# Performance work log

Measured on AMD Instinct MI355X. Metric: run time of the kernel, lower is better.

The kernel has to match this reference:

```python
import jax
import jax.numpy as jnp
from jax import lax
import numpy as np


D_MODEL = 2048
BATCH = 4
SEQ = 8192
DEPTH = 4

GRID_W = 64
CTX_LEN = 256
D_FF = 4 * D_MODEL
ROPE_BASE = 10000.0
NORM_EPS = 1e-6
Q_BLOCK = 128

MLA_HEADS = 4
MLA_Q_RANK = 512
MLA_KV_RANK = 256
MLA_NOPE = 128
MLA_ROPE = 64
MLA_V = 128

SWA_HEADS = 16
SWA_KV_HEADS = 2
SWA_HEAD_DIM = 64
WINDOW = 128
SWA_BLOCK = 128

MLSTM_HEADS = 4
MLSTM_QK = 64
MLSTM_V = 128
MLSTM_CHUNK = 64

D_MIX = MLA_HEADS * MLA_V + SWA_HEADS * SWA_HEAD_DIM + MLSTM_HEADS * MLSTM_V
IN_WIDTHS = (MLA_Q_RANK, MLA_KV_RANK, MLA_ROPE,
             SWA_HEADS * SWA_HEAD_DIM, SWA_KV_HEADS * SWA_HEAD_DIM, SWA_KV_HEADS * SWA_HEAD_DIM,
             MLSTM_HEADS * MLSTM_QK, MLSTM_HEADS * MLSTM_QK, MLSTM_HEADS * MLSTM_V,
             4 * MLSTM_HEADS, MLSTM_HEADS * MLSTM_V)
D_IN = sum(IN_WIDTHS)


F32 = jnp.float32


def rmsnorm(x, g):
    xf = x.astype(F32)
    y = xf * lax.rsqrt(jnp.mean(xf * xf, axis=-1, keepdims=True) + NORM_EPS)
    return y.astype(x.dtype) * g


def modulate_norm(x, g, shift, scale):
    return rmsnorm(x, g) * (1 + scale) + shift


def split_in(z):
    offs = [int(o) for o in np.cumsum(IN_WIDTHS)[:-1]]
    return jnp.split(z, offs, axis=-1)


def rope_tables(row, col, dim):
    half = dim // 2
    inv = ROPE_BASE ** (-jnp.arange(0, half, 2, dtype=F32) / half)
    ar = row[:, None].astype(F32) * inv
    ac = col[:, None].astype(F32) * inv
    ang = jnp.concatenate([ar, ar, ac, ac], axis=-1)
    return jnp.cos(ang), jnp.sin(ang)


def apply_rope(x, cos, sin):
    x1, x2, x3, x4 = jnp.split(x, 4, axis=-1)
    rot = jnp.concatenate([-x2, x1, -x4, x3], axis=-1)
    return x * cos[:, None].astype(x.dtype) + rot * sin[:, None].astype(x.dtype)


def softmax_with_sink(logits, sink):
    sink = jnp.broadcast_to(sink, logits.shape[:-1] + (1,))
    return jax.nn.softmax(jnp.concatenate([sink, logits], axis=-1), axis=-1)[..., 1:]


def mla_qkv(zq, zkv, zr, g_q, w_uq, g_kv, w_ukv, rope):
    B, T, _ = zq.shape
    q = (rmsnorm(zq, g_q) @ w_uq).reshape(B, T, MLA_HEADS, MLA_NOPE + MLA_ROPE)
    q_nope, q_rope = q[..., :MLA_NOPE], q[..., MLA_NOPE:]
    kv = (rmsnorm(zkv, g_kv) @ w_ukv).reshape(B, T, MLA_HEADS, MLA_NOPE + MLA_V)
    k_nope, v = kv[..., :MLA_NOPE], kv[..., MLA_NOPE:]
    k_rope = zr[:, :, None, :]
    if rope is not None:
        cos, sin = rope
        q_rope = apply_rope(q_rope, cos, sin)
        k_rope = apply_rope(k_rope, cos, sin)
    return q_nope, q_rope, k_nope, k_rope, v


def mla_attend(q_nope, q_rope, k_nope, k_rope, v):
    B, T, H, _ = q_nope.shape
    nb = T // Q_BLOCK
    scale = (MLA_NOPE + MLA_ROPE) ** -0.5
    kr = k_rope[:, :, 0]

    def blk(args):
        qn, qr = args
        s = jnp.einsum('bqhd,bkhd->bhqk', qn, k_nope) + jnp.einsum('bqhd,bkd->bhqk', qr, kr)
        p = jax.nn.softmax(s.astype(F32) * scale, axis=-1).astype(v.dtype)
        return jnp.einsum('bhqk,bkhd->bqhd', p, v)

    qn_b = q_nope.reshape(B, nb, Q_BLOCK, H, MLA_NOPE).swapaxes(0, 1)
    qr_b = q_rope.reshape(B, nb, Q_BLOCK, H, MLA_ROPE).swapaxes(0, 1)
    out = lax.map(blk, (qn_b, qr_b))
    return out.swapaxes(0, 1).reshape(B, T, H * MLA_V)


def gqa_sink_dense(q, k, v, sink):
    B, T, Hq, d = q.shape
    G = k.shape[2]
    R = Hq // G
    qg = q.reshape(B, T, G, R, d)
    s = jnp.einsum('bqgrd,bkgd->bgrqk', qg, k).astype(F32) * (d ** -0.5)
    p = softmax_with_sink(s, sink.reshape(G, R)[None, :, :, None, None].astype(F32)).astype(v.dtype)
    return jnp.einsum('bgrqk,bkgd->bqgrd', p, v).reshape(B, T, Hq * d)


def swa_latent(q, k, v, kc, vc, sink):
    B, S, Hq, d = q.shape
    G = SWA_KV_HEADS
    R = Hq // G
    Lc = kc.shape[1]
    nb = S // SWA_BLOCK
    span = SWA_BLOCK + 2 * WINDOW
    pad = ((0, 0), (WINDOW, WINDOW), (0, 0), (0, 0))
    kp = jnp.pad(k, pad)
    vp = jnp.pad(v, pad)
    qb = q.reshape(B, nb, SWA_BLOCK, G, R, d).swapaxes(0, 1)
    qi = jnp.arange(SWA_BLOCK)[:, None]
    ki = jnp.arange(span)[None, :]
    rel = ki - WINDOW - qi
    scale = d ** -0.5
    sink_b = sink.reshape(G, R)[None, :, :, None, None].astype(F32)

    def blk(args):
        j, qj = args
        kj = lax.dynamic_slice_in_dim(kp, j * SWA_BLOCK, span, axis=1)
        vj = lax.dynamic_slice_in_dim(vp, j * SWA_BLOCK, span, axis=1)
        u = j * SWA_BLOCK - WINDOW + ki
        valid = (jnp.abs(rel) <= WINDOW) & (u >= 0) & (u < S)
        s_loc = jnp.einsum('bqgrd,bkgd->bgrqk', qj, kj).astype(F32) * scale
        s_loc = jnp.where(valid, s_loc, -jnp.inf)
        s_ctx = jnp.einsum('bqgrd,bkgd->bgrqk', qj, kc).astype(F32) * scale
        p = softmax_with_sink(jnp.concatenate([s_ctx, s_loc], axis=-1), sink_b).astype(v.dtype)
        return (jnp.einsum('bgrqk,bkgd->bqgrd', p[..., :Lc], vc)
                + jnp.einsum('bgrqk,bkgd->bqgrd', p[..., Lc:], vj))

    out = lax.map(blk, (jnp.arange(nb), qb))
    return out.swapaxes(0, 1).reshape(B, S, Hq * d)


def mlstm_heads(zq, zk, zv, zg, gate_bias):
    B, T, _ = zq.shape
    q = zq.reshape(B, T, MLSTM_HEADS, MLSTM_QK).transpose(0, 2, 1, 3).astype(F32) * (MLSTM_QK ** -0.5)
    k = zk.reshape(B, T, MLSTM_HEADS, MLSTM_QK).transpose(0, 2, 1, 3).astype(F32)
    v = zv.reshape(B, T, MLSTM_HEADS, MLSTM_V).transpose(0, 2, 1, 3).astype(F32)
    g = (zg.reshape(B, T, 4, MLSTM_HEADS).astype(F32) + gate_bias.astype(F32)).transpose(2, 0, 3, 1)
    return q, k, v, g


def mlstm_zero_state(B):
    return (jnp.zeros((B, MLSTM_HEADS, MLSTM_QK, MLSTM_V), F32),
            jnp.zeros((B, MLSTM_HEADS, MLSTM_QK), F32),
            jnp.zeros((B, MLSTM_HEADS), F32))


def mlstm_chunkwise(q, k, v, i_pre, f_pre, state):
    B, H, T, dk = q.shape
    dv = v.shape[-1]
    L = MLSTM_CHUNK
    N = T // L
    qc = q.reshape(B, H, N, L, dk)
    kc = k.reshape(B, H, N, L, dk)
    vc = v.reshape(B, H, N, L, dv)
    ig = i_pre.reshape(B, H, N, L)
    b = jnp.cumsum(jax.nn.log_sigmoid(f_pre).reshape(B, H, N, L), axis=-1)
    g = b[..., -1]
    a = g[..., None] - b + ig
    a_max = jnp.max(a, axis=-1)
    w = jnp.exp(a - a_max[..., None])
    dC = jnp.einsum('bhnl,bhnld,bhnle->bhnde', w, kc, vc)
    dn = jnp.einsum('bhnl,bhnld->bhnd', w, kc)

    def step(carry, inp):
        C, n, m = carry
        g_c, am_c, dC_c, dn_c = inp
        m_new = jnp.maximum(g_c + m, am_c)
        decay = jnp.exp(g_c + m - m_new)
        grow = jnp.exp(am_c - m_new)
        C_new = decay[..., None, None] * C + grow[..., None, None] * dC_c
        n_new = decay[..., None] * n + grow[..., None] * dn_c
        return (C_new, n_new, m_new), (C, n, m)

    to_t = lambda t: jnp.moveaxis(t, 2, 0)
    final, (C_in, n_in, m_in) = lax.scan(step, state, (to_t(g), to_t(a_max), to_t(dC), to_t(dn)))
    C_in = jnp.moveaxis(C_in, 0, 2)
    n_in = jnp.moveaxis(n_in, 0, 2)
    m_in = jnp.moveaxis(m_in, 0, 2)
    causal = jnp.tril(jnp.ones((L, L), dtype=bool))
    d_log = jnp.where(causal, b[..., :, None] - b[..., None, :] + ig[..., None, :], -jnp.inf)
    inter_log = b + m_in[..., None]
    m_t = jnp.maximum(inter_log, jnp.max(d_log, axis=-1))
    s = jnp.einsum('bhnld,bhnsd->bhnls', qc, kc) * jnp.exp(d_log - m_t[..., None])
    inter_w = jnp.exp(inter_log - m_t)
    num = (jnp.einsum('bhnls,bhnse->bhnle', s, vc)
           + inter_w[..., None] * jnp.einsum('bhnld,bhnde->bhnle', qc, C_in))
    den = jnp.sum(s, axis=-1) + inter_w * jnp.einsum('bhnld,bhnd->bhnl', qc, n_in)
    h = num / jnp.maximum(jnp.abs(den), jnp.exp(-m_t))[..., None]
    return h.reshape(B, H, T, dv), final


def mlstm_bidir(q, k, v, g, init_f, init_b):
    h_f, st_f = mlstm_chunkwise(q, k, v, g[0], g[1], init_f)
    fl = lambda t: jnp.flip(t, axis=2)
    h_b, st_b = mlstm_chunkwise(fl(q), fl(k), fl(v), jnp.flip(g[2], axis=-1), jnp.flip(g[3], axis=-1), init_b)
    return h_f + fl(h_b), st_f, st_b


def mlstm_out(hm, zo, g_h, dtype):
    B, H, T, dv = hm.shape
    hn = rmsnorm(hm.transpose(0, 2, 1, 3), g_h.astype(F32))
    return (hn.reshape(B, T, H * dv) * jax.nn.sigmoid(zo.astype(F32))).astype(dtype)


def token_mixers(h, hc, w_in, mla_g_q, mla_w_uq, mla_g_kv, mla_w_ukv, swa_sink,
                 mlstm_gate_bias, mlstm_g_h, rope_mla, rope_swa, need_ctx):
    B = h.shape[0]
    z = split_in(h @ w_in)
    zc = split_in(hc @ w_in)

    qn, qr, kn, kr, vv = mla_qkv(z[0], z[1], z[2], mla_g_q, mla_w_uq, mla_g_kv, mla_w_ukv, rope_mla)
    qnc, qrc, knc, krc, vvc = mla_qkv(zc[0], zc[1], zc[2], mla_g_q, mla_w_uq, mla_g_kv, mla_w_ukv, None)
    y_mla = mla_attend(qn, qr, jnp.concatenate([knc, kn], axis=1),
                       jnp.concatenate([krc, kr], axis=1), jnp.concatenate([vvc, vv], axis=1))

    heads = lambda t, n: t.reshape(t.shape[0], t.shape[1], n, SWA_HEAD_DIM)
    cos_s, sin_s = rope_swa
    qs = apply_rope(heads(z[3], SWA_HEADS), cos_s, sin_s)
    ks = apply_rope(heads(z[4], SWA_KV_HEADS), cos_s, sin_s)
    vs = heads(z[5], SWA_KV_HEADS)
    qsc, ksc, vsc = heads(zc[3], SWA_HEADS), heads(zc[4], SWA_KV_HEADS), heads(zc[5], SWA_KV_HEADS)
    y_swa = swa_latent(qs, ks, vs, ksc, vsc, swa_sink)

    qm, km, vm, gm = mlstm_heads(z[6], z[7], z[8], z[9], mlstm_gate_bias)
    qmc, kmc, vmc, gmc = mlstm_heads(zc[6], zc[7], zc[8], zc[9], mlstm_gate_bias)
    zero = mlstm_zero_state(B)
    hmc, st_f, st_b = mlstm_bidir(qmc, kmc, vmc, gmc, zero, zero)
    hm, _, _ = mlstm_bidir(qm, km, vm, gm, st_f, st_b)
    y_mlstm = mlstm_out(hm, z[10], mlstm_g_h, h.dtype)

    y = jnp.concatenate([y_mla, y_swa, y_mlstm], axis=-1)
    if need_ctx:
        yc = jnp.concatenate([mla_attend(qnc, qrc, knc, krc, vvc),
                              gqa_sink_dense(qsc, ksc, vsc, swa_sink),
                              mlstm_out(hmc, zc[10], mlstm_g_h, hc.dtype)], axis=-1)
    else:
        yc = None
    return y, yc


def squared_relu_mlp(h, w1, w2):
    return jnp.square(jax.nn.relu(h @ w1)) @ w2


def setup_inputs(seed: int = 0) -> dict:
    key = jax.random.key(seed)
    ks = jax.random.split(key, 24)
    nrm = lambda k, shape, s: jax.random.normal(k, shape, F32) * s
    L, D = DEPTH, D_MODEL
    f_sel = jnp.array([0.0, 1.0, 0.0, 1.0], F32)[None, :, None]
    gate_bias = nrm(ks[14], (L, 4, MLSTM_HEADS), 0.1) + f_sel * jax.random.uniform(
        ks[15], (L, 4, MLSTM_HEADS), F32, minval=3.0, maxval=6.0)
    return {
        'x': nrm(ks[0], (BATCH, SEQ, D), 1.0),
        'c': nrm(ks[1], (BATCH, D), 1.0),
        'ctx': nrm(ks[2], (BATCH, CTX_LEN, D), 1.0),
        'c_ctx': nrm(ks[3], (D,), 1.0),
        'w_mod': nrm(ks[4], (L, D, 6 * D), 0.5 * D ** -0.5),
        'b_mod': nrm(ks[5], (L, 6 * D), 0.01),
        'g_norm1': 1.0 + nrm(ks[6], (L, D), 0.02),
        'g_norm2': 1.0 + nrm(ks[7], (L, D), 0.02),
        'w_in': nrm(ks[8], (L, D, D_IN), D ** -0.5),
        'mla_g_q': 1.0 + nrm(ks[9], (L, MLA_Q_RANK), 0.02),
        'mla_w_uq': nrm(ks[10], (L, MLA_Q_RANK, MLA_HEADS * (MLA_NOPE + MLA_ROPE)), MLA_Q_RANK ** -0.5),
        'mla_g_kv': 1.0 + nrm(ks[11], (L, MLA_KV_RANK), 0.02),
        'mla_w_ukv': nrm(ks[12], (L, MLA_KV_RANK, MLA_HEADS * (MLA_NOPE + MLA_V)), MLA_KV_RANK ** -0.5),
        'swa_sink': nrm(ks[13], (L, SWA_HEADS), 0.5),
        'mlstm_gate_bias': gate_bias,
        'mlstm_g_h': 1.0 + nrm(ks[16], (L, MLSTM_HEADS, MLSTM_V), 0.02),
        'w_out': nrm(ks[17], (L, D_MIX, D), D_MIX ** -0.5),
        'w_ff1': nrm(ks[18], (L, D, D_FF), D ** -0.5),
        'w_ff2': nrm(ks[19], (L, D_FF, D), D_FF ** -0.5),
        'g_final': 1.0 + nrm(ks[20], (D,), 0.02),
    }


def reference(x, c, ctx, c_ctx, w_mod, b_mod, g_norm1, g_norm2, w_in, mla_g_q, mla_w_uq,
              mla_g_kv, mla_w_ukv, swa_sink, mlstm_gate_bias, mlstm_g_h, w_out, w_ff1, w_ff2, g_final):
    B, S, D = x.shape
    rows = S // GRID_W
    row = jnp.repeat(jnp.arange(rows), GRID_W)
    col = jnp.tile(jnp.arange(GRID_W), rows)
    rope_mla = rope_tables(row, col, MLA_ROPE)
    rope_swa = rope_tables(row, col, SWA_HEAD_DIM)
    silu_c = jax.nn.silu(c)
    silu_cc = jax.nn.silu(c_ctx)
    xc = ctx
    for l in range(DEPTH):
        need_ctx = l < DEPTH - 1
        mod = silu_c @ w_mod[l] + b_mod[l]
        modc = silu_cc @ w_mod[l] + b_mod[l]
        sh1, sc1, gt1, sh2, sc2, gt2 = [m[:, None, :] for m in jnp.split(mod, 6, axis=-1)]
        sh1c, sc1c, gt1c, sh2c, sc2c, gt2c = jnp.split(modc, 6, axis=-1)
        h = modulate_norm(x, g_norm1[l], sh1, sc1)
        hc = modulate_norm(xc, g_norm1[l], sh1c, sc1c)
        y, yc = token_mixers(h, hc, w_in[l], mla_g_q[l], mla_w_uq[l], mla_g_kv[l], mla_w_ukv[l],
                             swa_sink[l], mlstm_gate_bias[l], mlstm_g_h[l], rope_mla, rope_swa, need_ctx)
        x = x + gt1 * (y @ w_out[l])
        x = x + gt2 * squared_relu_mlp(modulate_norm(x, g_norm2[l], sh2, sc2), w_ff1[l], w_ff2[l])
        if need_ctx:
            xc = xc + gt1c * (yc @ w_out[l])
            xc = xc + gt2c * squared_relu_mlp(modulate_norm(xc, g_norm2[l], sh2c, sc2c), w_ff1[l], w_ff2[l])
    return rmsnorm(x, g_final)
```

## Files before the change

kernel.hip:

```cpp
#include <hip/hip_runtime.h>
#include <cstdio>
#include <cstdint>
#include <cmath>


namespace pg8 {
#define PG8_LAS __attribute__((address_space(3)))
typedef unsigned short bf16_t;
typedef short bf16x8 __attribute__((ext_vector_type(8)));
typedef float f32x4 __attribute__((ext_vector_type(4)));
typedef unsigned u32x4 __attribute__((ext_vector_type(4)));
constexpr int BM = 256, BK = 64, HALF = 128, HTB = HALF * BK * 2  , STAGE_BYTES = 8 * HTB, NXCD = 8, WGM = 8;

__host__ __device__ __forceinline__ int lds_byte(int r, int c) { const int st = (r >> 4) * 2 + (c >> 5), rr = r & 15, cc = c & 31, ob = rr * 64 + cc * 2; return st * 1024 + (ob ^ (((ob >> 9) & 1) << 5)); }
__host__ __device__ __forceinline__ void stage_rc(int b, int& R, int& C) { const int st = b / 1024, sb = b % 1024, swz = sb ^ (((sb >> 9) & 1) << 5); R = (st >> 1) * 16 + swz / 64; C = (st & 1) * 32 + (swz % 64) / 2; }
__host__ __device__ __forceinline__ int perm32(int rho) { const int n = rho >> 4, i = rho & 15; return 8 * (i >> 2) + 4 * n + (i & 3); }

struct Unit { int pm, pn, k0, nt; };
struct Gemm { const bf16_t* A; const bf16_t* Bt; int M, N, K; };

struct StaticOrder {
    int nM, nN, nwg, G, c, fullnt;
    __host__ __device__ void init(int M, int N, int K, int G_, int c_) { nM = M / BM; nN = N / BM; nwg = nM * nN; G = G_; c = c_; fullnt = K / BK; }
    __host__ __device__ bool next(int i, Unit& u) const {
        const long L = (long)i * G + c; if (L >= nwg) return false;
        int wgid = (int)L; { const int q = nwg / NXCD, r = nwg % NXCD, xcd = wgid % NXCD, off = wgid / NXCD; wgid = (xcd < r ? xcd * (q + 1) : r * (q + 1) + (xcd - r) * q) + off; }
        const int nig = WGM * nN, gid = wgid / nig, fm = gid * WGM, gsz = (nM - fm) < WGM ? (nM - fm) : WGM;
        u.pm = fm + ((wgid % nig) % gsz); u.pn = (wgid % nig) / gsz; u.k0 = 0; u.nt = fullnt; return true;
    }
    __device__ __forceinline__ void a_ready(const Unit&) const {}
    __device__ __forceinline__ void done(const Unit&) const {}
};

struct LatentOrder {
    StaticOrder so; int nN, mode;
    __host__ __device__ void init(int N, int K, int G_, int c_, int mode_) { so.init(128 * BM, N, K, G_, c_); nN = N / BM; mode = mode_; }
    __host__ __device__ bool next(int i, Unit& u) const {
        if (so.next(i, u)) { u.pm = u.pm + u.pm / 32 + 1; return true; }
        const long L = (long)i * so.G + so.c - so.nwg;
        if (mode == 1) { if (L >= 4 * nN) return false; u.pm = 33 * (int)(L / nN); u.pn = (int)(L % nN); u.k0 = 0; u.nt = so.fullnt; return true; }
        if (mode == 2) { if (L >= 32 * nN) return false; const int tile = (int)(L >> 3), ks = (int)(L & 7); u.pm = 33 * (tile / nN); u.pn = tile % nN; u.nt = so.fullnt >> 3; u.k0 = ks * u.nt; return true; }
        return false;
    }
    __device__ __forceinline__ void a_ready(const Unit&) const {}
    __device__ __forceinline__ void done(const Unit&) const {}
};

__device__ __forceinline__ unsigned cvt_pk_bf16(float lo, float hi) { unsigned r; asm volatile("v_cvt_pk_bf16_f32 %0, %1, %2" : "=v"(r) : "v"(lo), "v"(hi)); return r; }
typedef float f32x2 __attribute__((ext_vector_type(2)));

typedef float f32x2v __attribute__((ext_vector_type(2))); typedef __bf16 bf16x2v __attribute__((ext_vector_type(2)));
__device__ __forceinline__ unsigned pkbf(float lo, float hi) { f32x2v v = {lo, hi}; bf16x2v b = __builtin_convertvector(v, bf16x2v); return __builtin_bit_cast(unsigned, b); }

template <int ACT, bool GATES, bool NORMED> struct EpiBf16 {
    static constexpr bool PERM = true, AFTER_DRAIN = false;
    bf16_t* O; int ldc; float* gates; const unsigned long long* rowss; const long long* bias; int ldb;
    __device__ __forceinline__ void operator()(const f32x4 (&acc)[2][2][4][2], const Unit& u, int wr, int wc, int fr, int fq) const {
        const int row0 = u.pm * BM + wr * 64 + fr; const int col0 = u.pn * BM + wc * 32 + 8 * fq;
        f32x4 bv[2][2];
        if (NORMED) { const int bb = u.pm / 33, bp = (u.pm - bb * 33 == 0) ? 4 : bb; const long long* bptr = bias + (size_t)bp * ldb + col0;
#pragma unroll
            for (int bj = 0; bj < 2; ++bj)
#pragma unroll
                for (int n = 0; n < 2; ++n)
#pragma unroll
                    for (int e = 0; e < 4; ++e) bv[bj][n][e] = (float)bptr[bj * HALF + 4 * n + e] * 2.3283064365386963e-10f; }
#pragma unroll
        for (int ai = 0; ai < 2; ++ai)
#pragma unroll
            for (int m = 0; m < 4; ++m) { const int row = row0 + ai * HALF + m * 16; bf16_t* rowp = O + (size_t)row * ldc + col0;
                float rstd = 1.f; if (NORMED) rstd = __builtin_amdgcn_rsqf((float)rowss[row] * (1.f / 2048.f / 16777216.f) + 1e-6f);
#pragma unroll
                for (int bj = 0; bj < 2; ++bj) { f32x4 v0 = acc[ai][bj][m][0], v1 = acc[ai][bj][m][1];
                    if (NORMED) { v0 = v0 * rstd + bv[bj][0]; v1 = v1 * rstd + bv[bj][1]; }
                    if (GATES) { if (bj == 0 && u.pn == 12 && wc == 2 && fq < 2) { float* gp = gates + (size_t)row * 16 + 8 * fq; *(f32x4*)gp = v0; *(f32x4*)(gp + 4) = v1; } }
                    if (ACT == 2) {
#pragma unroll
                        for (int e = 0; e < 4; ++e) { float a = v0[e] > 0.f ? v0[e] : 0.f; v0[e] = a * a; float b = v1[e] > 0.f ? v1[e] : 0.f; v1[e] = b * b; } }
                    u32x4 w; w.x = pkbf(v0[0], v0[1]); w.y = pkbf(v0[2], v0[3]); w.z = pkbf(v1[0], v1[1]); w.w = pkbf(v1[2], v1[3]);
                    *(u32x4*)(rowp + bj * HALF) = w; } }
    }
};
struct EpiResid {
    static constexpr bool PERM = false, AFTER_DRAIN = false;
    bf16_t* X; const float* modl; int goff; float* slab; int fullnt;
    bf16_t* hx; const float* ng; const float* nsc; unsigned long long* rowss;
    __device__ __forceinline__ void operator()(const f32x4 (&acc)[2][2][4][2], const Unit& u, int wr, int wc, int fr, int fq) const {
        const int bb = u.pm / 33, bp = (u.pm - bb * 33 == 0) ? 4 : bb;
        const int col0 = u.pn * BM + wc * 32 + 4 * fq;
        if (u.nt != fullnt) {
            float* sp0 = slab + ((size_t)(u.k0 / u.nt) * 1024 + bb * 256 + wr * 64 + fr) * 2048 + col0;
#pragma unroll
            for (int ai = 0; ai < 2; ++ai)
#pragma unroll
                for (int m = 0; m < 4; ++m) { float* sp = sp0 + (size_t)(ai * HALF + m * 16) * 2048;
#pragma unroll
                    for (int bj = 0; bj < 2; ++bj)
#pragma unroll
                        for (int n = 0; n < 2; ++n) *(f32x4*)(sp + bj * HALF + n * 16) = acc[ai][bj][m][n]; }
            return;
        }
        const float* gate = modl + (size_t)bp * 12288 + goff;
        f32x4 gv[2][2], gm[2][2];
#pragma unroll
        for (int bj = 0; bj < 2; ++bj)
#pragma unroll
            for (int n = 0; n < 2; ++n) { gv[bj][n] = *(const f32x4*)(gate + col0 + bj * HALF + n * 16);
                if (hx) { const f32x4 g4 = *(const f32x4*)(ng + col0 + bj * HALF + n * 16), s4 = *(const f32x4*)(nsc + (size_t)bp * 12288 + col0 + bj * HALF + n * 16); gm[bj][n] = g4 * (s4 + 1.f); } }
        const int hc = u.pn * BM + wc * 32 + ((fq & 1) ? 16 + 4 * (fq - 1) : 4 * fq);
        u32x4 xr[4][2]; float tots[4];
#define ER_LOAD(g) do { const bf16_t* xp_ = X + (size_t)(u.pm * BM + ((g) >> 2) * HALF + wr * 64 + ((g) & 3) * 16 + fr) * 2048 + hc; \
        _Pragma("unroll") for (int bj = 0; bj < 2; ++bj) xr[(g) & 3][bj] = *(const u32x4*)(xp_ + bj * HALF); } while (0)
        ER_LOAD(0); ER_LOAD(1); ER_LOAD(2); ER_LOAD(3);
        asm volatile("" ::: "memory");
#pragma unroll
        for (int g = 0; g < 8; ++g) { const int ai = g >> 2, m = g & 3; const int row = u.pm * BM + ai * HALF + wr * 64 + m * 16 + fr; float ss = 0.f;
#pragma unroll
            for (int bj = 0; bj < 2; ++bj) { const u32x4 raw = xr[g & 3][bj];
                const auto lx = __builtin_amdgcn_permlane16_swap(raw[0], raw[2], false, false); const auto ly = __builtin_amdgcn_permlane16_swap(raw[1], raw[3], false, false);
                unsigned xw[2][2], hw[2][2];
#pragma unroll
                for (int n = 0; n < 2; ++n) { const unsigned wx = lx[n], wy = ly[n];
                    f32x4 xv = {__uint_as_float(wx << 16), __uint_as_float(wx & 0xffff0000u), __uint_as_float(wy << 16), __uint_as_float(wy & 0xffff0000u)};
                    xv = xv + gv[bj][n] * acc[ai][bj][m][n]; xw[n][0] = pkbf(xv[0], xv[1]); xw[n][1] = pkbf(xv[2], xv[3]);
                    if (hx) { ss += (xv[0] * xv[0] + xv[1] * xv[1]) + (xv[2] * xv[2] + xv[3] * xv[3]); const f32x4 hv = xv * gm[bj][n]; hw[n][0] = pkbf(hv[0], hv[1]); hw[n][1] = pkbf(hv[2], hv[3]); } }
                { const auto sx = __builtin_amdgcn_permlane16_swap(xw[0][0], xw[1][0], false, false); const auto sy = __builtin_amdgcn_permlane16_swap(xw[0][1], xw[1][1], false, false);
                  *(u32x4*)(X + (size_t)row * 2048 + bj * HALF + hc) = (u32x4){sx[0], sy[0], sx[1], sy[1]}; }
                if (hx) { const auto rx = __builtin_amdgcn_permlane16_swap(hw[0][0], hw[1][0], false, false); const auto ry = __builtin_amdgcn_permlane16_swap(hw[0][1], hw[1][1], false, false);
                    *(u32x4*)(hx + (size_t)row * 2048 + bj * HALF + hc) = (u32x4){rx[0], ry[0], rx[1], ry[1]}; } }
            if (hx) {
                const auto r1 = __builtin_amdgcn_permlane16_swap(__float_as_uint(ss), __float_as_uint(ss), false, false); ss = __uint_as_float(r1[0]) + __uint_as_float(r1[1]);
                const auto r2 = __builtin_amdgcn_permlane32_swap(__float_as_uint(ss), __float_as_uint(ss), false, false); tots[m] = __uint_as_float(r2[0]) + __uint_as_float(r2[1]);
                if (m == 3) { const float mine = fq == 0 ? tots[0] : fq == 1 ? tots[1] : fq == 2 ? tots[2] : tots[3];
                    atomicAdd(rowss + (u.pm * BM + ai * HALF + wr * 64 + fq * 16 + fr), (unsigned long long)(mine * 16777216.f)); } }
            asm volatile("" ::: "memory");
            if (g + 4 < 8) { ER_LOAD(g + 4); asm volatile("" ::: "memory"); } }
#undef ER_LOAD
    }
};

template <class Epi, class Sched, bool ALIGN_EPI = false, bool SP2 = false>
__device__ __forceinline__ void gemm_phase(PG8_LAS unsigned char* lds, const Gemm g, const Sched& S, const Epi& E) {
    int tid_l = threadIdx.x; asm volatile("" : "+v"(tid_l));
    const int tid = tid_l, wid = __builtin_amdgcn_readfirstlane(tid >> 6), lane = tid & 63, wr = wid >> 2, wc = wid & 3, fr = lane & 15, fq = lane >> 4;
    const int K = g.K;
    unsigned voffA[2], voffB[2];
#pragma unroll
    for (int i = 0; i < 2; ++i) { int R, C; stage_rc(tid * 16 + i * 8192, R, C); const int Rb = Epi::PERM ? ((R & ~31) + perm32(R & 31)) : R;
        voffA[i] = (unsigned)(R * K + C) * 2u; voffB[i] = (unsigned)(Rb * K + C) * 2u; }
    const size_t kstep = (size_t)(BK * 2);
    const size_t hstep = (size_t)HALF * K * 2;
    const size_t tstep = 2 * hstep;
    const unsigned ldsw = (unsigned)wid * 1024u;
    const int aoff = lds_byte(wr * 64 + fr, fq * 8), boff = lds_byte(wc * 32 + fr, fq * 8);
#define PG8_SA(b, h) (((b) * 2 + (h)) * HTB)
#define PG8_SB(b, h) ((4 + (b) * 2 + (h)) * HTB)
#define PG8_STAGE(bufoff, gbase, voff) do { _Pragma("unroll") for (int _i = 0; _i < 2; ++_i) \
        __builtin_amdgcn_global_load_lds((const unsigned*)((const char*)(gbase) + (voff)[_i]), (PG8_LAS unsigned*)(lds + (bufoff) + ldsw + _i * 8192), 16, 0, 0); } while (0)
#define PG8_LDA(dst, b, h) do { _Pragma("unroll") for (int m = 0; m < 4; ++m) _Pragma("unroll") for (int k = 0; k < 2; ++k) dst[m][k] = *(const PG8_LAS bf16x8*)(lds + PG8_SA(b, h) + aoff + m * 2048 + k * 1024); } while (0)
#define PG8_LDB(dst, b, h) do { _Pragma("unroll") for (int n = 0; n < 2; ++n) _Pragma("unroll") for (int k = 0; k < 2; ++k) dst[n][k] = *(const PG8_LAS bf16x8*)(lds + PG8_SB(b, h) + boff + n * 2048 + k * 1024); } while (0)
#define PG8_MMA(ai, bj, At, Bt) do { __builtin_amdgcn_s_setprio(1); _Pragma("unroll") for (int m = 0; m < 4; ++m) _Pragma("unroll") for (int n = 0; n < 2; ++n) _Pragma("unroll") for (int k = 0; k < 2; ++k) \
        acc[ai][bj][m][n] = __builtin_amdgcn_mfma_f32_16x16x32_bf16(Bt[n][k], At[m][k], acc[ai][bj][m][n], 0, 0, 0); __builtin_amdgcn_s_setprio(0); } while (0)
#define PG8_WAIT_V(n) asm volatile("s_waitcnt vmcnt(" #n ")" ::: "memory")
#define PG8_WAIT_L(n) asm volatile("s_waitcnt lgkmcnt(" #n ")" ::: "memory")
#define PG8_BAR __builtin_amdgcn_s_barrier()
#define PG8_SCHED __builtin_amdgcn_sched_barrier(0)
    Unit cur, nxt; int ui = 0;
    if (!S.next(0, cur)) return;
    f32x4 acc[2][2][4][2];
#pragma unroll
    for (int a = 0; a < 2; ++a)
#pragma unroll
        for (int b = 0; b < 2; ++b)
#pragma unroll
            for (int m = 0; m < 4; ++m)
#pragma unroll
                for (int n = 0; n < 2; ++n) acc[a][b][m][n] = (f32x4){0.f, 0.f, 0.f, 0.f};
    bf16x8 At[4][2], B0[2][2], B1[2][2];
    int nt = cur.nt;
    const char* cA = (const char*)g.A + (size_t)cur.pm * tstep + (size_t)cur.k0 * kstep; const char* cB = (const char*)g.Bt + (size_t)cur.pn * tstep + (size_t)cur.k0 * kstep;
    S.a_ready(cur);
    if constexpr (SP2) {
        PG8_STAGE(PG8_SB(0, 0), cB, voffB); PG8_STAGE(PG8_SB(0, 1), cB + hstep, voffB); PG8_STAGE(PG8_SA(0, 0), cA, voffA); PG8_STAGE(PG8_SA(0, 1), cA + hstep, voffA);
        if (wr == 1) PG8_BAR;
        PG8_WAIT_V(2); PG8_BAR;
        PG8_STAGE(PG8_SB(1, 0), cB + kstep, voffB); PG8_STAGE(PG8_SA(1, 0), cA + kstep, voffA); PG8_STAGE(PG8_SB(1, 1), cB + hstep + kstep, voffB);
        PG8_WAIT_V(6); PG8_BAR;
    } else {
        PG8_STAGE(PG8_SB(0, 0), cB, voffB); PG8_STAGE(PG8_SA(0, 0), cA, voffA); PG8_STAGE(PG8_SB(0, 1), cB + hstep, voffB); PG8_STAGE(PG8_SA(0, 1), cA + hstep, voffA);
        if (wr == 1) PG8_BAR;
        PG8_WAIT_V(4); PG8_BAR;
        PG8_STAGE(PG8_SB(1, 0), cB + kstep, voffB); PG8_STAGE(PG8_SA(1, 0), cA + kstep, voffA); PG8_STAGE(PG8_SB(1, 1), cB + hstep + kstep, voffB);
        PG8_WAIT_V(6); PG8_BAR;
    }
    for (;;) {
        const bool has_next = S.next(ui + 1, nxt);
        const char* nA = has_next ? (const char*)g.A + (size_t)nxt.pm * tstep + (size_t)nxt.k0 * kstep : cA; const char* nB = has_next ? (const char*)g.Bt + (size_t)nxt.pn * tstep + (size_t)nxt.k0 * kstep : cB;
        for (int t = 0; t < nt; t += 2) {
            const bool last = (t == nt - 2);
            const char* a1 = cA + (size_t)(t + 1) * kstep;
            const char* a2 = last ? nA : cA + (size_t)(t + 2) * kstep; const char* b2 = last ? nB : cB + (size_t)(t + 2) * kstep;
            const char* a3 = a2 + kstep; const char* b3 = b2 + kstep;
            if (last && has_next) S.a_ready(nxt);
            if constexpr (SP2) {
            PG8_LDB(B0, 0, 0); PG8_LDB(B1, 0, 1); PG8_SCHED; PG8_LDA(At, 0, 0); PG8_STAGE(PG8_SA(1, 1), a1 + hstep, voffA);
            PG8_WAIT_V(8); PG8_WAIT_L(0); PG8_BAR; PG8_MMA(0, 0, At, B0); PG8_MMA(0, 1, At, B1); PG8_BAR; PG8_SCHED;
            PG8_LDA(At, 0, 1); PG8_STAGE(PG8_SB(0, 0), b2, voffB); PG8_STAGE(PG8_SB(0, 1), b2 + hstep, voffB); PG8_STAGE(PG8_SA(0, 0), a2, voffA);
            PG8_WAIT_V(8); PG8_WAIT_L(0); PG8_BAR; PG8_MMA(1, 0, At, B0); PG8_MMA(1, 1, At, B1); PG8_BAR; PG8_SCHED;
            PG8_LDB(B0, 1, 0); PG8_LDB(B1, 1, 1); PG8_SCHED; PG8_LDA(At, 1, 0); PG8_STAGE(PG8_SA(0, 1), a2 + hstep, voffA);
            PG8_WAIT_V(8); PG8_WAIT_L(0); PG8_BAR; PG8_MMA(0, 0, At, B0); PG8_MMA(0, 1, At, B1); PG8_BAR; PG8_SCHED;
            PG8_LDA(At, 1, 1); PG8_STAGE(PG8_SB(1, 0), b3, voffB); PG8_STAGE(PG8_SB(1, 1), b3 + hstep, voffB); PG8_STAGE(PG8_SA(1, 0), a3, voffA);
            PG8_WAIT_V(8); PG8_WAIT_L(0); PG8_BAR; PG8_MMA(1, 0, At, B0); PG8_MMA(1, 1, At, B1); PG8_BAR; PG8_SCHED;
            } else {
            PG8_LDB(B0, 0, 0); PG8_SCHED; PG8_LDA(At, 0, 0); PG8_STAGE(PG8_SA(1, 1), a1 + hstep, voffA);
            PG8_WAIT_L(8); PG8_BAR; PG8_WAIT_L(0); PG8_MMA(0, 0, At, B0); PG8_BAR; PG8_SCHED;
            PG8_LDB(B1, 0, 1); PG8_STAGE(PG8_SB(0, 0), b2, voffB);
            PG8_BAR; PG8_WAIT_L(0); PG8_MMA(0, 1, At, B1); PG8_BAR;
            PG8_LDA(At, 0, 1); PG8_STAGE(PG8_SA(0, 0), a2, voffA);
            PG8_BAR; PG8_WAIT_L(0); PG8_MMA(1, 0, At, B0); PG8_BAR; PG8_SCHED;
            PG8_STAGE(PG8_SB(0, 1), b2 + hstep, voffB);
            PG8_WAIT_V(6); PG8_BAR; PG8_MMA(1, 1, At, B1); PG8_BAR;
            PG8_LDB(B0, 1, 0); PG8_SCHED; PG8_LDA(At, 1, 0); PG8_STAGE(PG8_SA(0, 1), a2 + hstep, voffA);
            PG8_WAIT_L(8); PG8_BAR; PG8_WAIT_L(0); PG8_MMA(0, 0, At, B0); PG8_BAR; PG8_SCHED;
            PG8_LDB(B1, 1, 1); PG8_STAGE(PG8_SB(1, 0), b3, voffB);
            PG8_BAR; PG8_WAIT_L(0); PG8_MMA(0, 1, At, B1); PG8_BAR;
            PG8_LDA(At, 1, 1); PG8_STAGE(PG8_SA(1, 0), a3, voffA);
            PG8_BAR; PG8_WAIT_L(0); PG8_MMA(1, 0, At, B0); PG8_BAR; PG8_SCHED;
            PG8_STAGE(PG8_SB(1, 1), b3 + hstep, voffB);
            PG8_WAIT_V(6); PG8_BAR; PG8_MMA(1, 1, At, B1); PG8_BAR;
            }
        }
        if constexpr (ALIGN_EPI) { if (wr == 0) PG8_BAR; }
        if constexpr (!Epi::AFTER_DRAIN) { E(acc, cur, wr, wc, fr, fq); S.done(cur); }
        if (!has_next) break;
#pragma unroll
        for (int a = 0; a < 2; ++a)
#pragma unroll
            for (int b = 0; b < 2; ++b)
#pragma unroll
                for (int m = 0; m < 4; ++m)
#pragma unroll
                    for (int n = 0; n < 2; ++n) acc[a][b][m][n] = (f32x4){0.f, 0.f, 0.f, 0.f};
        cur = nxt; cA = nA; cB = nB; nt = cur.nt; ++ui;
        if constexpr (ALIGN_EPI) { if (wr == 1) PG8_BAR; }
    }
    PG8_WAIT_V(0);
    if constexpr (!ALIGN_EPI) { if (wr == 0) PG8_BAR; }
    PG8_BAR;
    if constexpr (Epi::AFTER_DRAIN) { E.fused(acc, cur, wr, wc, fr, fq, lds, wid, lane); S.done(cur); }
#undef PG8_SA
#undef PG8_SB
#undef PG8_STAGE
#undef PG8_LDA
#undef PG8_LDB
#undef PG8_MMA
#undef PG8_WAIT_V
#undef PG8_WAIT_L
#undef PG8_BAR
#undef PG8_SCHED
}
}
#define LAS __attribute__((address_space(3)))
typedef __attribute__((address_space(1))) unsigned gu32;
#define XB_TMO      128
#define XB_XCNT(j)  (256  + 64 * (j))
#define XB_XSUB(j)  (1280 + 64 * (j))
#define XB_XGEN(j)  (2304 + 64 * (j))
#define XB_TOP      3328
#define XB_TOPGEN   3392
#define XCD_BAR_WORDS 3456
#define XB_SPIN_CAP (1u << 18)

__device__ __forceinline__ unsigned xb_ld(unsigned* p)              { return __hip_atomic_load(p, __ATOMIC_RELAXED, __HIP_MEMORY_SCOPE_AGENT); }
__device__ __forceinline__ unsigned xb_add(unsigned* p, unsigned v) { return __hip_atomic_fetch_add(p, v, __ATOMIC_RELAXED, __HIP_MEMORY_SCOPE_AGENT); }
__device__ __forceinline__ unsigned xb_xcc_id() { return (unsigned)__builtin_amdgcn_s_getreg((3 << 11) | 20) & 0xFu; }
#define XB_SPIN(cond, bar) do { unsigned _sp = 0; while (cond) { __builtin_amdgcn_s_sleep(1); \
    if ((++_sp & 255u) == 0u) { if (xb_ld(&(bar)[XB_TMO])) break; if (_sp > XB_SPIN_CAP) { atomicAdd(&(bar)[XB_TMO], 1u); break; } } } } while (0)

struct XcdBarrier {
    unsigned* bar; unsigned x;
    volatile LAS unsigned* st;
};

__device__ __forceinline__ XcdBarrier xcd_barrier_post(unsigned* bar, volatile LAS unsigned* st) {
    XcdBarrier b; b.bar = bar; b.x = xb_xcc_id(); b.st = st;
    if (threadIdx.x == 0) (void)xb_add(&bar[XB_XCNT(b.x)], 1u);
    return b;
}
__device__ __forceinline__ void xcd_barrier_complete(unsigned* bar, unsigned x, unsigned& nloc, unsigned& nx) {
    const unsigned G = gridDim.x * gridDim.y * gridDim.z;
    unsigned sum, cnt, mine, sp = 0u;
    for (;;) {
        sum = 0u; cnt = 0u; mine = 0u;
#pragma unroll
        for (unsigned j = 0; j < 16; ++j) { const unsigned c = xb_ld(&bar[XB_XCNT(j)]); sum += c; cnt += (c > 0u) ? 1u : 0u; mine = (j == x) ? c : mine; }
        if (sum == G) break;
        __builtin_amdgcn_s_sleep(1);
        if ((++sp & 255u) == 0u) { if (xb_ld(&bar[XB_TMO])) break; if (sp > XB_SPIN_CAP) { atomicAdd(&bar[XB_TMO], 1u); break; } }
    }
    nloc = mine > 0u ? mine : 1u; nx = cnt > 0u ? cnt : 1u;
}

__device__ __forceinline__ void xcd_barrier(const XcdBarrier& b) {
    asm volatile("s_waitcnt vmcnt(0)" ::: "memory");
    __syncthreads();
    if (threadIdx.x == 0) {
        unsigned* bar = b.bar;
        __builtin_amdgcn_s_waitcnt(0);
        unsigned nloc = b.st[0], nx = b.st[1];
        if (nloc == 0u) { xcd_barrier_complete(bar, b.x, nloc, nx); b.st[0] = nloc; b.st[1] = nx; }
        const unsigned old = xb_add(&bar[XB_XSUB(b.x)], 1u);
        const unsigned gen = old / nloc;
        if (old + 1u == (gen + 1u) * nloc) {
            __builtin_amdgcn_fence(__ATOMIC_RELEASE, "agent");
            asm volatile("s_waitcnt vmcnt(0)" ::: "memory");
            const unsigned og = xb_add(&bar[XB_TOP], 1u);
            const unsigned tg = og / nx;
            if (og + 1u == (tg + 1u) * nx) xb_add(&bar[XB_TOPGEN], 1u);
            else XB_SPIN(xb_ld(&bar[XB_TOPGEN]) == tg, bar);
            __builtin_amdgcn_fence(__ATOMIC_ACQUIRE, "agent");
            xb_add(&bar[XB_XGEN(b.x)], 1u);
            asm volatile("s_waitcnt vmcnt(0)" ::: "memory");
        } else {
            XB_SPIN(xb_ld(&bar[XB_XGEN(b.x)]) == gen, bar);
            __builtin_amdgcn_fence(__ATOMIC_ACQUIRE, "agent");
            asm volatile("s_waitcnt vmcnt(0)" ::: "memory");
        }
    }
    __syncthreads();
}

typedef unsigned short bf16;
typedef unsigned v4u __attribute__((ext_vector_type(4)));
typedef unsigned v2u __attribute__((ext_vector_type(2)));
typedef float f32x4 __attribute__((ext_vector_type(4)));
typedef float f32x16 __attribute__((ext_vector_type(16)));
typedef short bf16x8 __attribute__((ext_vector_type(8)));
typedef short s16x4 __attribute__((ext_vector_type(4)));
#define GAS __attribute__((address_space(1)))

constexpr int NWAVES = 8, NTHR = 512;
constexpr int NB = 4, SEQ = 8192, CTX = 256, TB = SEQ + CTX, MTOK = NB * TB, DM = 2048, DFF = 8192, DIN = 3664, DINP = 3840, DEPTH = 4;
constexpr int ZQ = 0, ZKV = 512, ZR = 768, ZSQ = 832, ZSK = 1856, ZSV = 1984, ZMQ = 2112, ZMK = 2368, ZMV = 2624, ZMG = 3136, ZMO = 3152;
constexpr int NSTEP = 132;
constexpr float NORM_EPS = 1e-6f;
constexpr float LOG2E = 1.4426950408889634f;

constexpr size_t MiB = 1u << 20;
constexpr size_t WS_CTL = 0, CTL_ZERO_BYTES = 1 * MiB;
constexpr size_t WS_MOD = 1 * MiB, WS_WIN = 2 * MiB, WS_WUQ = 17 * MiB, WS_WUKV = 18 * MiB, WS_WOUT = 19 * MiB, WS_W1 = 27 * MiB, WS_W2 = 59 * MiB;
constexpr size_t WS_X = 91 * MiB, WS_H = 355 * MiB, WS_GATES = 487 * MiB, WS_DC = 490 * MiB, WS_DN = 622 * MiB, WS_SC = 624 * MiB, WS_BIG = 625 * MiB;
constexpr size_t BG_Z = 0, BG_ZQN = 248 * MiB, BG_ZKVN = 281 * MiB, BG_KR = 298 * MiB, BG_QM = 303 * MiB, BG_KVM = 353 * MiB, BG_Y = 419 * MiB, BG_END = 551 * MiB;
constexpr size_t WS_SLAB = WS_BIG + BG_END;
constexpr size_t WS_STAT = WS_SLAB + 64 * MiB;
constexpr size_t WS_WSET1 = WS_STAT + 5 * MiB;
constexpr size_t WSET_BYTES = 89 * MiB;
constexpr size_t WS_END = WS_WSET1 + WSET_BYTES;
constexpr int BIASW = DINP + DFF;
static_assert((size_t)MTOK * DM * 4 == 264 * MiB && (size_t)MTOK * DFF * 2 <= BG_END && (size_t)MTOK * DINP * 2 <= BG_ZQN, "ws map");
constexpr int CW_BAR = 4096;

constexpr int RING_BYTES = 131072, LDSCTL_OFF = 138240  , MISC_OFF = LDSCTL_OFF + 320, LDS_BYTES = 147456;

#define LDS_WAIT() asm volatile("s_waitcnt lgkmcnt(0)" ::: "memory")
__device__ __forceinline__ float bf2f(unsigned h) { return __uint_as_float(h << 16); }
__device__ __forceinline__ unsigned pk2(float lo, float hi) { return pg8::pkbf(lo, hi); }
__device__ __forceinline__ float wave_sum(float v) {
#pragma unroll
    for (int o = 1; o < 64; o <<= 1) v += __shfl_xor(v, o);
    return v;
}
__device__ __forceinline__ float wave_max(float v) {
#pragma unroll
    for (int o = 1; o < 64; o <<= 1) v = fmaxf(v, __shfl_xor(v, o));
    return v;
}
__device__ __forceinline__ float fexp2(float x) { return __builtin_amdgcn_exp2f(x); }
__device__ __forceinline__ float fexp(float x) { return __builtin_amdgcn_exp2f(x * LOG2E); }
__device__ __forceinline__ float sigmoidf_(float x) { return 1.f / (1.f + fexp(-x)); }
__device__ __forceinline__ float sigmoid_fast(float x) { return __builtin_amdgcn_rcpf(1.f + fexp(-x)); }
__device__ __forceinline__ float row16_sum(float v) {
    v += __int_as_float(__builtin_amdgcn_mov_dpp(__float_as_int(v), 0xB1, 0xf, 0xf, true));
    v += __int_as_float(__builtin_amdgcn_mov_dpp(__float_as_int(v), 0x4E, 0xf, 0xf, true));
    v += __int_as_float(__builtin_amdgcn_mov_dpp(__float_as_int(v), 0x124, 0xf, 0xf, true));
    v += __int_as_float(__builtin_amdgcn_mov_dpp(__float_as_int(v), 0x128, 0xf, 0xf, true));
    return v;
}
__device__ __forceinline__ float logsigf_(float x) { return fminf(x, 0.f) - log1pf(expf(-fabsf(x))); }
__device__ __forceinline__ float logsig_fast(float x) { return fminf(x, 0.f) - 0.6931471805599453f * __builtin_amdgcn_logf(1.f + fexp(-fabsf(x))); }
__device__ __forceinline__ void rope_cs(int pos, int i, float& c, float& s) {
    const float inv = fexp2(-0.8304820237218406f * (float)i);
    float rev = (float)pos * inv * 0.15915494309189535f; rev -= floorf(rev);
    c = __builtin_amdgcn_cosf(rev); s = __builtin_amdgcn_sinf(rev);
}

__device__ __forceinline__ void phase_mod(const float* c, const float* c_ctx, const float* w_mod, const float* b_mod, float* MOD, LAS unsigned char* L, int wg, int G, int tid) {
    LAS float* sv = (LAS float*)L;
    LAS float* red = (LAS float*)(L + 40960);
    for (int i = tid; i < 5 * DM; i += NTHR) { const int b = i / DM, k = i - b * DM; const float v = b < 4 ? c[b * DM + k] : c_ctx[k]; sv[i] = v / (1.f + expf(-v)); }
    __syncthreads();
    const int wave = tid >> 6, lane = tid & 63;
    for (int item = wg; item < DEPTH * 192; item += G) {
        const int l = item / 192, cg = item - l * 192;
        const float* W = w_mod + (size_t)l * DM * 12288 + cg * 64 + lane;
        float a0 = 0.f, a1 = 0.f, a2 = 0.f, a3 = 0.f, a4 = 0.f;
        const int k0 = wave * 256;
#pragma unroll 8
        for (int k = k0; k < k0 + 256; ++k) { const float w = W[(size_t)k * 12288];
            a0 += sv[k] * w; a1 += sv[DM + k] * w; a2 += sv[2 * DM + k] * w; a3 += sv[3 * DM + k] * w; a4 += sv[4 * DM + k] * w; }
        red[(wave * 5 + 0) * 64 + lane] = a0; red[(wave * 5 + 1) * 64 + lane] = a1; red[(wave * 5 + 2) * 64 + lane] = a2; red[(wave * 5 + 3) * 64 + lane] = a3; red[(wave * 5 + 4) * 64 + lane] = a4;
        __syncthreads();
        if (tid < 320) { const int b = tid >> 6, ln = tid & 63; float s = 0.f;
#pragma unroll
            for (int w = 0; w < 8; ++w) s += red[(w * 5 + b) * 64 + ln];
            MOD[(size_t)(l * 5 + b) * 12288 + cg * 64 + ln] = s + b_mod[l * 12288 + cg * 64 + ln]; }
        __syncthreads();
    }
}

__device__ __forceinline__ void transpose_item(const float* W, int K, int N, int NP, bf16* WT, LAS float* scr, int item, int lane, const LAS float* tab, long long* bias, int ldb) {
    const int nblk = NP / 32, kb = item / nblk, nb = item - kb * nblk, k0 = 64 * kb, n0 = 32 * nb;
    const int n = n0 + (lane & 31); const bool okn = n < N;
    float wv_[32];
    const float* wp = W + (size_t)(k0 + (lane >> 5)) * N + (okn ? n : 0);
#pragma unroll
    for (int i = 0; i < 32; ++i) wv_[i] = wp[(size_t)(2 * i) * N];
#pragma unroll
    for (int i = 0; i < 32; ++i) { if (!okn) wv_[i] = 0.f; scr[(2 * i + (lane >> 5)) * 33 + (lane & 31)] = wv_[i]; }
    if (tab != nullptr) {
        const LAS float* tp = tab + k0 + (lane >> 5);
#pragma unroll
        for (int bp = 0; bp < 5; ++bp) { float s = 0.f;
#pragma unroll
            for (int i = 0; i < 32; ++i) s += tp[bp * 2048 + 2 * i] * wv_[i];
            s += __shfl_xor(s, 32);
            if (lane < 32) atomicAdd((unsigned long long*)(bias + (size_t)bp * ldb + n), (unsigned long long)(long long)(s * 4294967296.f)); }
    }
    LDS_WAIT(); asm volatile("" ::: "memory");
    const int c = lane & 7;
#pragma unroll
    for (int j = 0; j < 4; ++j) { const int nn = (lane >> 3) + 8 * j; const LAS float* s = scr + (8 * c) * 33 + nn;
        v4u o; o.x = pk2(s[0 * 33], s[1 * 33]); o.y = pk2(s[2 * 33], s[3 * 33]); o.z = pk2(s[4 * 33], s[5 * 33]); o.w = pk2(s[6 * 33], s[7 * 33]);
        *(v4u*)(WT + (size_t)(n0 + nn) * K + k0 + 8 * c) = o; }
    LDS_WAIT(); asm volatile("" ::: "memory");
}
struct ConvSrc { const float *w_in, *w_uq, *w_ukv, *w_out, *w1, *w2; };
struct ConvDst { bf16 *win, *wuq, *wukv, *wout, *w1, *w2; };
constexpr int CV_I1 = (DM / 64) * (DFF / 32), CV_I2 = (DFF / 64) * (DM / 32), CV_IOUT = (DM / 64) * (DM / 32), CV_IIN = (DM / 64) * (DINP / 32), CV_IUQ = (512 / 64) * (768 / 32), CV_IUKV = (256 / 64) * (1024 / 32);
constexpr int CV_A_SPLIT = 4352, CV_B_SPLIT = 6400;
__device__ __forceinline__ void conv_load_tab(LAS float* tab, const float* modl, int which  , int tid) {
    __syncthreads();
    for (int i = tid; i < 5 * DM; i += NTHR) { const int bp = i / DM, k = i - bp * DM; tab[i] = modl[(size_t)bp * 12288 + which * DM + k]; }
    __syncthreads();
}
__device__ __forceinline__ void conv_A(const ConvSrc s, const ConvDst d, int l, int lo, int hi, int worker, int nworkers, LAS float* scr, const LAS float* tab, long long* biasl, int lane) {
    for (int it = lo + worker; it < hi; it += nworkers) transpose_item(s.w1 + (size_t)l * DM * DFF, DM, DFF, DFF, d.w1, scr, it, lane, tab, biasl + DINP, BIASW);
}
__device__ __forceinline__ void conv_B(const ConvSrc s, const ConvDst d, int l, int lo, int hi, int worker, int nworkers, LAS float* scr, int lane) {
    for (int it = lo + worker; it < hi; it += nworkers) transpose_item(s.w2 + (size_t)l * DFF * DM, DFF, DM, DM, d.w2, scr, it, lane, nullptr, nullptr, 0);
}
__device__ __forceinline__ void conv_CD(const ConvSrc s, const ConvDst d, int l, int worker, int nworkers, LAS float* scr, const LAS float* tab, long long* biasl, int lane) {
    for (int it = worker; it < CV_IOUT + CV_IIN + CV_IUQ + CV_IUKV; it += nworkers) {
        int r = it;
        if (r < CV_IIN) { transpose_item(s.w_in + (size_t)l * DM * DIN, DM, DIN, DINP, d.win, scr, r, lane, tab, biasl, BIASW); continue; } r -= CV_IIN;
        if (r < CV_IOUT) { transpose_item(s.w_out + (size_t)l * DM * DM, DM, DM, DM, d.wout, scr, r, lane, nullptr, nullptr, 0); continue; } r -= CV_IOUT;
        if (r < CV_IUQ) { transpose_item(s.w_uq + (size_t)l * 512 * 768, 512, 768, 768, d.wuq, scr, r, lane, nullptr, nullptr, 0); continue; } r -= CV_IUQ;
        transpose_item(s.w_ukv + (size_t)l * 256 * 1024, 256, 1024, 1024, d.wukv, scr, r, lane, nullptr, nullptr, 0);
    }
}

__device__ __forceinline__ void phase_first(const float* xin, const float* ctxin, bf16* X, bf16* HX, unsigned long long* rowss, const float* g, const float* modl, int gw, int NGW, int lane) {
    const int rs = (int)(((long long)MTOK * gw) / NGW), re = (int)(((long long)MTOK * (gw + 1)) / NGW);
    f32x4 gm[4][2], cur[4][2], nxt[4][2]; int bpc = -1;
#define PF_LOAD(dst, r_) do { const int b_ = (r_) / TB, p_ = (r_) - b_ * TB; const float* s_ = (p_ < CTX ? ctxin + (size_t)(b_ * CTX + p_) * DM : xin + (size_t)(b_ * SEQ + p_ - CTX) * DM) + 8 * lane; \
        _Pragma("unroll") for (int j = 0; j < 4; ++j) { dst[j][0] = *(const f32x4*)(s_ + 512 * j); dst[j][1] = *(const f32x4*)(s_ + 512 * j + 4); } } while (0)
    if (rs < re) PF_LOAD(cur, rs);
    for (int r = rs; r < re; ++r) {
        if (r + 1 < re) PF_LOAD(nxt, r + 1);
        const int b = r / TB, p = r - b * TB, bp = p < CTX ? 4 : b;
        if (bp != bpc) { bpc = bp; const float* gp = g + 8 * lane; const float* scp = modl + (size_t)bp * 12288 + DM + 8 * lane;
#pragma unroll
            for (int j = 0; j < 4; ++j)
#pragma unroll
                for (int h = 0; h < 2; ++h) gm[j][h] = *(const f32x4*)(gp + 512 * j + 4 * h) * (*(const f32x4*)(scp + 512 * j + 4 * h) + 1.f); }
        float ss = 0.f;
#pragma unroll
        for (int j = 0; j < 4; ++j)
#pragma unroll
            for (int h = 0; h < 2; ++h) { const f32x4 v = cur[j][h]; ss += (v.x * v.x + v.y * v.y) + (v.z * v.z + v.w * v.w); }
        ss = wave_sum(ss); if (lane == 0) rowss[r] = (unsigned long long)(ss * 16777216.f);
        bf16* xo = X + (size_t)r * DM + 8 * lane; bf16* ho = HX + (size_t)r * DM + 8 * lane;
#pragma unroll
        for (int j = 0; j < 4; ++j) { const f32x4 v0 = cur[j][0], v1 = cur[j][1], h0 = v0 * gm[j][0], h1 = v1 * gm[j][1];
            *(v4u*)(xo + 512 * j) = (v4u){pk2(v0.x, v0.y), pk2(v0.z, v0.w), pk2(v1.x, v1.y), pk2(v1.z, v1.w)};
            *(v4u*)(ho + 512 * j) = (v4u){pk2(h0.x, h0.y), pk2(h0.z, h0.w), pk2(h1.x, h1.y), pk2(h1.z, h1.w)}; }
#pragma unroll
        for (int j = 0; j < 4; ++j) { cur[j][0] = nxt[j][0]; cur[j][1] = nxt[j][1]; }
    }
#undef PF_LOAD
}
__device__ __forceinline__ void phase_ctxfix(bf16* X, bf16* HX, unsigned long long* rowss, const float* slab, const float* fixgate, const float* g, const float* nsc, int gw, int NGW, int lane) {
    for (int cr = gw; cr < NB * CTX; cr += NGW) {
        const int b = cr / CTX, p = cr - b * CTX; const size_t r = (size_t)b * TB + p;
        unsigned long long* xr = (unsigned long long*)(X + r * DM) + lane; const f32x4* sp = (const f32x4*)(slab + (size_t)cr * DM) + lane; const f32x4* fg = (const f32x4*)fixgate + lane;
        f32x4 v[8]; float ss = 0.f;
#pragma unroll
        for (int j = 0; j < 8; ++j) { f32x4 acc = sp[64 * j];
#pragma unroll
            for (int s = 1; s < 8; ++s) acc = acc + sp[(size_t)s * (1024 * DM / 4) + 64 * j];
            const unsigned long long xw = xr[64 * j]; const unsigned w0 = (unsigned)xw, w1 = (unsigned)(xw >> 32);
            v[j] = (f32x4){__uint_as_float(w0 << 16), __uint_as_float(w0 & 0xffff0000u), __uint_as_float(w1 << 16), __uint_as_float(w1 & 0xffff0000u)} + fg[64 * j] * acc; ss += (v[j].x * v[j].x + v[j].y * v[j].y) + (v[j].z * v[j].z + v[j].w * v[j].w); }
        ss = wave_sum(ss); if (lane == 0) rowss[r] = (unsigned long long)(ss * 16777216.f);
        const f32x4* gp = (const f32x4*)g + lane; const f32x4* scp = (const f32x4*)nsc + lane;
        unsigned long long* o8 = (unsigned long long*)(HX + r * DM) + lane;
#pragma unroll
        for (int j = 0; j < 8; ++j) { xr[64 * j] = (unsigned long long)pk2(v[j].x, v[j].y) | ((unsigned long long)pk2(v[j].z, v[j].w) << 32); const f32x4 gg = gp[64 * j], sc = scp[64 * j];
            o8[64 * j] = (unsigned long long)pk2(v[j].x * gg.x * (1.f + sc.x), v[j].y * gg.y * (1.f + sc.y)) | ((unsigned long long)pk2(v[j].z * gg.z * (1.f + sc.z), v[j].w * gg.w * (1.f + sc.w)) << 32); }
    }
}
__device__ __forceinline__ void phase_final(const bf16* X, float* out, const float* g, int gw, int NGW, int lane) {
    const int qs = (int)(((long long)NB * SEQ * gw) / NGW), qe = (int)(((long long)NB * SEQ * (gw + 1)) / NGW);
    f32x4 gg[4][2]; v4u cur[4], nxt[4];
#pragma unroll
    for (int j = 0; j < 4; ++j) { gg[j][0] = *(const f32x4*)(g + 512 * j + 8 * lane); gg[j][1] = *(const f32x4*)(g + 512 * j + 8 * lane + 4); }
#define FN_LOAD(dst, q_) do { const int b_ = (q_) / SEQ; const bf16* s_ = X + ((size_t)b_ * TB + CTX + ((q_) - b_ * SEQ)) * DM + 8 * lane; \
        _Pragma("unroll") for (int j = 0; j < 4; ++j) dst[j] = *(const v4u*)(s_ + 512 * j); } while (0)
    if (qs < qe) FN_LOAD(cur, qs);
    for (int q = qs; q < qe; ++q) {
        if (q + 1 < qe) FN_LOAD(nxt, q + 1);
        f32x4 v[4][2]; float ss = 0.f;
#pragma unroll
        for (int j = 0; j < 4; ++j) { const v4u w = cur[j];
            v[j][0] = (f32x4){__uint_as_float(w.x << 16), __uint_as_float(w.x & 0xffff0000u), __uint_as_float(w.y << 16), __uint_as_float(w.y & 0xffff0000u)};
            v[j][1] = (f32x4){__uint_as_float(w.z << 16), __uint_as_float(w.z & 0xffff0000u), __uint_as_float(w.w << 16), __uint_as_float(w.w & 0xffff0000u)};
#pragma unroll
            for (int h = 0; h < 2; ++h) ss += (v[j][h].x * v[j][h].x + v[j][h].y * v[j][h].y) + (v[j][h].z * v[j][h].z + v[j][h].w * v[j][h].w); }
        const float rstd = rsqrtf(wave_sum(ss) * (1.f / DM) + NORM_EPS);
        float* o = out + (size_t)q * DM + 8 * lane;
#pragma unroll
        for (int j = 0; j < 4; ++j)
#pragma unroll
            for (int h = 0; h < 2; ++h) *(f32x4*)(o + 512 * j + 4 * h) = v[j][h] * rstd * gg[j][h];
#pragma unroll
        for (int j = 0; j < 4; ++j) cur[j] = nxt[j];
    }
#undef FN_LOAD
}

__device__ __forceinline__ void rope4(const bf16* src, bf16* dst, int i0, const float (&cr)[4], const float (&sr)[4], const float (&cc)[4], const float (&sc)[4]) {
    const v2u r1 = *(const v2u*)(src + i0), r2 = *(const v2u*)(src + 16 + i0), r3 = *(const v2u*)(src + 32 + i0), r4 = *(const v2u*)(src + 48 + i0);
    float x1[4] = {bf2f(r1.x & 0xffffu), bf2f(r1.x >> 16), bf2f(r1.y & 0xffffu), bf2f(r1.y >> 16)};
    float x2[4] = {bf2f(r2.x & 0xffffu), bf2f(r2.x >> 16), bf2f(r2.y & 0xffffu), bf2f(r2.y >> 16)};
    float x3[4] = {bf2f(r3.x & 0xffffu), bf2f(r3.x >> 16), bf2f(r3.y & 0xffffu), bf2f(r3.y >> 16)};
    float x4[4] = {bf2f(r4.x & 0xffffu), bf2f(r4.x >> 16), bf2f(r4.y & 0xffffu), bf2f(r4.y >> 16)};
    float o1[4], o2[4], o3[4], o4[4];
#pragma unroll
    for (int e = 0; e < 4; ++e) { o1[e] = x1[e] * cr[e] - x2[e] * sr[e]; o2[e] = x2[e] * cr[e] + x1[e] * sr[e]; o3[e] = x3[e] * cc[e] - x4[e] * sc[e]; o4[e] = x4[e] * cc[e] + x3[e] * sc[e]; }
    *(v2u*)(dst + i0) = (v2u){pk2(o1[0], o1[1]), pk2(o1[2], o1[3])}; *(v2u*)(dst + 16 + i0) = (v2u){pk2(o2[0], o2[1]), pk2(o2[2], o2[3])};
    *(v2u*)(dst + 32 + i0) = (v2u){pk2(o3[0], o3[1]), pk2(o3[2], o3[3])}; *(v2u*)(dst + 48 + i0) = (v2u){pk2(o4[0], o4[1]), pk2(o4[2], o4[3])};
}
__device__ __forceinline__ void phase_e1(bf16* Z, bf16* ZQN, bf16* ZKVN, bf16* KR, const float* gq, const float* gkv, int wg, int G, int wave, int lane, bool do_rope = true) {
    const int n5 = (NB * 4 * NSTEP / 2) % G, tot5 = 4 * n5 + 5 * (G - n5);
    const int c0 = wg < n5 ? 4 * wg : 4 * n5 + 5 * (wg - n5), c1 = wg + 1 < n5 ? 4 * (wg + 1) : 4 * n5 + 5 * (wg + 1 - n5);
    const int rs = (int)(((long long)MTOK * c0) / tot5), re = (int)(((long long)MTOK * c1) / tot5);
    for (int r0 = rs + wave; r0 < re; r0 += 2 * NWAVES)
#pragma unroll
    for (int rr = 0; rr < 2; ++rr) {
        const int r = r0 + rr * NWAVES; if (r >= re) break;
        const int b = r / TB, p = r - b * TB; const bool latent = p >= CTX && do_rope; const int t = p - CTX;
        bf16* z = Z + (size_t)r * DINP;
        { const v4u raw = *(const v4u*)(z + ZQ + 8 * lane); float f[8]; float ss = 0.f;
#pragma unroll
          for (int e = 0; e < 4; ++e) { f[2 * e] = bf2f(raw[e] & 0xffffu); f[2 * e + 1] = bf2f(raw[e] >> 16); ss += f[2 * e] * f[2 * e] + f[2 * e + 1] * f[2 * e + 1]; }
          const float rstd = rsqrtf(wave_sum(ss) * (1.f / 512.f) + NORM_EPS);
          const f32x4 g0 = *(const f32x4*)(gq + 8 * lane), g1 = *(const f32x4*)(gq + 8 * lane + 4);
          v4u o; o.x = pk2(f[0] * rstd * g0.x, f[1] * rstd * g0.y); o.y = pk2(f[2] * rstd * g0.z, f[3] * rstd * g0.w); o.z = pk2(f[4] * rstd * g1.x, f[5] * rstd * g1.y); o.w = pk2(f[6] * rstd * g1.z, f[7] * rstd * g1.w);
          *(v4u*)(ZQN + (size_t)r * 512 + 8 * lane) = o; }
        { const v2u raw = *(const v2u*)(z + ZKV + 4 * lane); float f[4] = {bf2f(raw.x & 0xffffu), bf2f(raw.x >> 16), bf2f(raw.y & 0xffffu), bf2f(raw.y >> 16)};
          const float ss = (f[0] * f[0] + f[1] * f[1]) + (f[2] * f[2] + f[3] * f[3]);
          const float rstd = rsqrtf(wave_sum(ss) * (1.f / 256.f) + NORM_EPS);
          const f32x4 g0 = *(const f32x4*)(gkv + 4 * lane);
          *(v2u*)(ZKVN + (size_t)r * 256 + 4 * lane) = (v2u){pk2(f[0] * rstd * g0.x, f[1] * rstd * g0.y), pk2(f[2] * rstd * g0.z, f[3] * rstd * g0.w)}; }
        if (latent) {
            const int prow = t >> 6, pcol = t & 63, i0 = 4 * (lane & 3);
            float cr[4], sr[4], cc[4], sc[4];
#pragma unroll
            for (int e = 0; e < 4; ++e) { rope_cs(prow, i0 + e, cr[e], sr[e]); rope_cs(pcol, i0 + e, cc[e], sc[e]); }
            { bf16* hp = z + ZSQ + 64 * (lane >> 2); rope4(hp, hp, i0, cr, sr, cc, sc); }
            if (lane < 8) { bf16* hp = z + ZSK + 64 * (lane >> 2); rope4(hp, hp, i0, cr, sr, cc, sc); }
            else if (lane < 12) rope4(z + ZR, KR + (size_t)r * 64, i0, cr, sr, cc, sc);
        } else {
            if (lane < 8) *(v4u*)(KR + (size_t)r * 64 + 8 * lane) = *(const v4u*)(z + ZR + 8 * lane);
        }
    }
}

#define MFMA16(a, b, c) __builtin_amdgcn_mfma_f32_16x16x32_bf16((a), (b), (c), 0, 0, 0)
__device__ __forceinline__ bf16x8 gather8(LAS const unsigned char* base, int stride) {
    bf16x8 r;
#pragma unroll
    for (int j = 0; j < 8; ++j) r[j] = *(LAS const short*)(base + j * stride);
    return r;
}
__device__ __forceinline__ bf16x8 colfrag8(LAS const unsigned char* tile, int row0, int col0, int stride, int lane) {
    typedef short v4i16_ __attribute__((ext_vector_type(4)));
    LAS const unsigned char* p = tile + (row0 + 8 * (lane >> 4) + ((lane & 15) >> 2)) * stride + (col0 + 4 * (lane & 3)) * 2;
    const s16x4 lo = __builtin_bit_cast(s16x4, __builtin_amdgcn_ds_read_tr16_b64_v4i16((LAS v4i16_*)p));
    const s16x4 hi = __builtin_bit_cast(s16x4, __builtin_amdgcn_ds_read_tr16_b64_v4i16((LAS v4i16_*)(p + 4 * stride)));
    return __builtin_shufflevector(lo, hi, 0, 1, 2, 3, 4, 5, 6, 7);
}
__device__ __forceinline__ void chain_step_rows(int dir, int i, int& seg, int& c) { seg = i >= 4; const int ii = seg ? i - 4 : i; c = dir == 0 ? ii : (seg ? 127 - ii : 3 - ii); }
__device__ __forceinline__ float scan_sum(float v, int dir, int lane) {
#pragma unroll
    for (int o = 1; o < 64; o <<= 1) { const float t = dir == 0 ? __shfl_up(v, o) : __shfl_down(v, o); const bool ok = dir == 0 ? (lane >= o) : (lane + o < 64); if (ok) v += t; }
    return v;
}
__device__ __forceinline__ float scan_max(float v, int dir, int lane) {
#pragma unroll
    for (int o = 1; o < 64; o <<= 1) { const float t = dir == 0 ? __shfl_up(v, o) : __shfl_down(v, o); const bool ok = dir == 0 ? (lane >= o) : (lane + o < 64); if (ok) v = fmaxf(v, t); }
    return v;
}

__device__ __forceinline__ void mlstm_a(const bf16* Z, const float* GATES, const float* gbias  , bf16* DC, float* DN, float* SC, LAS unsigned char* L, int wg, int G, int tid) {
    const int wave = tid >> 6, lane = tid & 63, fr = lane & 15, fq = lane >> 4, half = wave >> 2, w4 = wave & 3, t256 = tid & 255;
    LAS unsigned char* kt = L + half * 36864;
    LAS unsigned char* vt = kt + 18432;
    LAS float* wv = (LAS float*)(kt + 35840);
    constexpr int NP = NB * 4 * NSTEP / 2;
    for (int pair = wg; pair < NP; pair += G) {
        const int item = 2 * pair + half;
        const int b = item / (4 * NSTEP), h = (item / NSTEP) & 3, cc0 = item % NSTEP, seg = cc0 >= 4, c = seg ? cc0 - 4 : cc0;
        const int row0 = b * TB + (seg ? CTX : 0) + 64 * c;
        const int step0 = seg ? 4 + c : c, step1 = seg ? 4 + 127 - c : 3 - c;
        if (w4 < 2) {
            const int dir = w4; const size_t sidx = (size_t)((b * 4 + h) * 2 + dir) * NSTEP + (dir == 0 ? step0 : step1);
            const size_t row = (size_t)(row0 + lane);
            const float ip = GATES[row * 16 + (2 * dir) * 4 + h] + gbias[(2 * dir) * 4 + h];
            const float fp = GATES[row * 16 + (2 * dir + 1) * 4 + h] + gbias[(2 * dir + 1) * 4 + h];
            const float bs = scan_sum(logsigf_(fp), dir, lane);
            const float g = __shfl(bs, dir == 0 ? 63 : 0);
            const float a = g - bs + ip, amax = wave_max(a);
            wv[dir * 64 + lane] = expf(a - amax);
            if (lane == 0) { SC[sidx * 4 + 0] = g; SC[sidx * 4 + 1] = amax; }
        }
        v4u kraw[2], vraw[4];
#pragma unroll
        for (int i2 = 0; i2 < 2; ++i2) { const int c2 = t256 + 256 * i2; kraw[i2] = *(const v4u*)(Z + (size_t)(row0 + (c2 >> 3)) * DINP + ZMK + h * 64 + (c2 & 7) * 8); }
#pragma unroll
        for (int i2 = 0; i2 < 4; ++i2) { const int c2 = t256 + 256 * i2; vraw[i2] = *(const v4u*)(Z + (size_t)(row0 + (c2 >> 4)) * DINP + ZMV + h * 128 + (c2 & 15) * 8); }
        __syncthreads();
#pragma unroll
        for (int i2 = 0; i2 < 2; ++i2) { const int c2 = t256 + 256 * i2, krow_ = c2 >> 3, kcc_ = c2 & 7;
#pragma unroll
            for (int dir = 0; dir < 2; ++dir) { const float w = wv[dir * 64 + krow_]; v4u o;
#pragma unroll
                for (int e = 0; e < 4; ++e) o[e] = pk2(bf2f(kraw[i2][e] & 0xffffu) * w, bf2f(kraw[i2][e] >> 16) * w);
                *(LAS v4u*)(kt + dir * 9216 + krow_ * 144 + kcc_ * 16) = o; } }
#pragma unroll
        for (int i2 = 0; i2 < 4; ++i2) { const int c2 = t256 + 256 * i2; *(LAS v4u*)(vt + (c2 >> 4) * 272 + (c2 & 15) * 16) = vraw[i2]; }
        __syncthreads();
        if (w4 < 2) { const int dir = w4; const size_t sidx = (size_t)((b * 4 + h) * 2 + dir) * NSTEP + (dir == 0 ? step0 : step1); float s = 0.f;
#pragma unroll 8
            for (int j = 0; j < 64; ++j) s += bf2f(*(LAS const unsigned short*)(kt + dir * 9216 + j * 144 + lane * 2));
            DN[sidx * 64 + lane] = s; }
        {
            bf16x8 bfr[2][2];
#pragma unroll
            for (int et = 0; et < 2; ++et)
#pragma unroll
                for (int ks = 0; ks < 2; ++ks) bfr[et][ks] = colfrag8(vt, 32 * ks, 16 * (2 * w4 + et), 272, lane);
            const int ecol = 16 * (2 * w4 + (fq & 1)) + 4 * (fq & ~1);
#pragma unroll
            for (int dir = 0; dir < 2; ++dir) {
                bf16* dcp = DC + ((size_t)((b * 4 + h) * 2 + dir) * NSTEP + (dir == 0 ? step0 : step1)) * 8192;
#pragma unroll
                for (int dt = 0; dt < 4; ++dt) { f32x4 acc0 = {0.f, 0.f, 0.f, 0.f}, acc1 = {0.f, 0.f, 0.f, 0.f};
#pragma unroll
                    for (int ks = 0; ks < 2; ++ks) { const bf16x8 af = colfrag8(kt + dir * 9216, 32 * ks, 16 * dt, 144, lane); acc0 = MFMA16(bfr[0][ks], af, acc0); acc1 = MFMA16(bfr[1][ks], af, acc1); }
                    const auto sx = __builtin_amdgcn_permlane16_swap(pk2(acc0[0], acc0[1]), pk2(acc1[0], acc1[1]), false, false);
                    const auto sy = __builtin_amdgcn_permlane16_swap(pk2(acc0[2], acc0[3]), pk2(acc1[2], acc1[3]), false, false);
                    *(v4u*)(dcp + (16 * dt + fr) * 128 + ecol) = (v4u){sx[0], sy[0], sx[1], sy[1]}; } } }
        __syncthreads();
    }
}
__device__ __forceinline__ void mlstm_scan(bf16* DC, float* DN, float* SC, int wg, int G, int tid) {
    for (int unit = wg; unit < 32 * 8; unit += G) {
        const int chain = unit >> 3, slice = unit & 7;
        unsigned* dc = (unsigned*)(DC + (size_t)chain * NSTEP * 8192 + slice * 1024) + tid;
        float* dn = DN + (size_t)chain * NSTEP * 64 + (tid & 63);
        float* sc = SC + (size_t)chain * NSTEP * 4;
        const bool has_n = (slice == 0) && (tid < 64), rec_m = (slice == 0) && (tid == 0);
        float C0 = 0.f, C1 = 0.f, n = 0.f, m = 0.f;
        for (int i = 0; i < NSTEP; i += 12) {
            unsigned v[12]; float nv[12], g[12], am[12];
#pragma unroll
            for (int k = 0; k < 12; ++k) { v[k] = dc[(size_t)(i + k) * 4096]; g[k] = sc[(i + k) * 4]; am[k] = sc[(i + k) * 4 + 1]; nv[k] = has_n ? dn[(i + k) * 64] : 0.f; }
#pragma unroll
            for (int k = 0; k < 12; ++k) {
                const float mn = fmaxf(g[k] + m, am[k]), decay = expf(g[k] + m - mn), grow = expf(am[k] - mn);
                dc[(size_t)(i + k) * 4096] = pk2(C0, C1);
                C0 = decay * C0 + grow * bf2f(v[k] & 0xffffu); C1 = decay * C1 + grow * bf2f(v[k] >> 16);
                if (has_n) { dn[(i + k) * 64] = n; n = decay * n + grow * nv[k]; }
                if (rec_m) sc[(i + k) * 4 + 2] = m;
                m = mn;
            }
        }
    }
}
__device__ __forceinline__ void mlstm_c_phase(int u_first, int G, bool skip_ctx, const bf16* Z, const float* GATES, const float* gbias, const float* gh  , const bf16* DC, const float* DN, const float* SC,
                                              bf16* Y, LAS unsigned char* L, int tid) {
    const int wave = tid >> 6, lane = tid & 63, fr = lane & 15, fq = lane >> 4, dir = wave >> 2, w4 = wave & 3, t256 = tid & 255;
    LAS unsigned char* QS = L;
    LAS unsigned char* KS2 = L + 9216;
    LAS unsigned char* VS2 = L + 18432;
    LAS unsigned char* CS = L + 35840 + dir * 17408;
    LAS unsigned char* SS = L + 70656 + dir * 18432;
    LAS unsigned char* QW = SS + 9216;
    LAS float* HM = (LAS float*)(L + 70656);
    constexpr int HMS = 132;
    LAS float* VEC = (LAS float*)(L + 107520 + dir * 2048);
    LAS float* bq = VEC, *uu = VEC + 64, *iwv = VEC + 128, *emt = VEC + 192, *den = VEC + 256, *nin = VEC + 320;
    constexpr int NU = NB * 4 * NSTEP;
    v4u pq, pk, pv[2], pc[4]; float pig = 0.f, pfp = 0.f, pmin = 0.f, pnin = 0.f;
#define MC_DECODE(U) const int b = (U) / (4 * NSTEP), h = ((U) / NSTEP) & 3, cc0 = (U) % NSTEP, seg = cc0 >= 4, c = seg ? cc0 - 4 : cc0; \
    const int row0 = b * TB + (seg ? CTX : 0) + 64 * c; const int chain = (b * 4 + h) * 2 + dir; \
    const int step = dir == 0 ? (seg ? 4 + c : c) : (seg ? 4 + 127 - c : 3 - c); const size_t sidx = (size_t)chain * NSTEP + step
#define MC_NEXT(U) do { (U) += G; while (skip_ctx && (U) < NU && ((U) % NSTEP) < 4) (U) += G; } while (0)
#define MC_LOAD_A(U) do { MC_DECODE(U); (void)chain; (void)step; { const int row = tid >> 3, ch = tid & 7; const bf16* zr = Z + (size_t)(row0 + row) * DINP + h * 64 + ch * 8; pq = *(const v4u*)(zr + ZMQ); pk = *(const v4u*)(zr + ZMK); } \
        if (w4 == 0) { const size_t row = (size_t)(row0 + lane); pig = GATES[row * 16 + (2 * dir) * 4 + h] + gbias[(2 * dir) * 4 + h]; pfp = GATES[row * 16 + (2 * dir + 1) * 4 + h] + gbias[(2 * dir + 1) * 4 + h]; \
                       pmin = SC[sidx * 4 + 2]; pnin = DN[sidx * 64 + lane]; } } while (0)
#define MC_LOAD_C(U) do { MC_DECODE(U); (void)chain; (void)step; const bf16* cin = DC + sidx * 8192; \
        _Pragma("unroll") for (int i2 = 0; i2 < 2; ++i2) { const int c2 = tid + NTHR * i2; pv[i2] = *(const v4u*)(Z + (size_t)(row0 + (c2 >> 4)) * DINP + ZMV + h * 128 + (c2 & 15) * 8); } \
        _Pragma("unroll") for (int k = 0; k < 4; ++k) { const int c2 = t256 + 256 * k; pc[k] = *(const v4u*)(cin + (c2 >> 4) * 128 + (c2 & 15) * 8); } } while (0)
    int unit = u_first; while (skip_ctx && unit < NU && (unit % NSTEP) < 4) unit += G;
    if (unit < NU) { MC_LOAD_A(unit); MC_LOAD_C(unit); }
    for (; unit < NU; ) {
    int tl_ = tid; asm volatile("" : "+v"(tl_));
    const int wave = tl_ >> 6, lane = tl_ & 63, fr = lane & 15, fq = lane >> 4, dir = wave >> 2, w4 = wave & 3, t256 = tl_ & 255; const int tid = tl_;
    LAS unsigned char* CS = L + 35840 + dir * 17408; LAS unsigned char* SS = L + 70656 + dir * 18432; LAS unsigned char* QW = SS + 9216;
    LAS float* VEC = (LAS float*)(L + 107520 + dir * 2048); LAS float* bq = VEC, *uu = VEC + 64, *iwv = VEC + 128, *emt = VEC + 192, *den = VEC + 256, *nin = VEC + 320;
    MC_DECODE(unit); (void)chain; (void)step; (void)sidx;
    { const int row = tid >> 3, ch = tid & 7; v4u o;
#pragma unroll
      for (int e = 0; e < 4; ++e) o[e] = pk2(bf2f(pq[e] & 0xffffu) * 0.125f, bf2f(pq[e] >> 16) * 0.125f);
      *(LAS v4u*)(QS + row * 144 + ch * 16) = o;
      *(LAS v4u*)(KS2 + row * 144 + ch * 16) = pk; }
#pragma unroll
    for (int i2 = 0; i2 < 2; ++i2) { const int c2 = tid + NTHR * i2; *(LAS v4u*)(VS2 + (c2 >> 4) * 272 + (c2 & 15) * 16) = pv[i2]; }
#pragma unroll
    for (int k = 0; k < 4; ++k) { const int c2 = t256 + 256 * k; *(LAS v4u*)(CS + (c2 >> 4) * 272 + (c2 & 15) * 16) = pc[k]; }
    if (w4 == 0) {
        const float bs = scan_sum(logsigf_(pfp), dir, lane);
        const float u = pig - bs, pm = scan_max(u, dir, lane), m_in = pmin;
        const float mt = bs + fmaxf(m_in, pm);
        bq[lane] = bs - mt; uu[lane] = u; iwv[lane] = fexp(bs + m_in - mt); emt[lane] = fexp(-mt); nin[lane] = pnin;
    }
    __syncthreads();
    int unext = unit; MC_NEXT(unext);
    if (unext < NU) MC_LOAD_A(unext);
    v4u zo[2]; f32x4 ghv[2];
    { const int c8 = 8 * (lane & 15); const bf16* zp = Z + (size_t)(row0 + 8 * wave + (lane >> 4)) * DINP + ZMO + h * 128 + c8;
      zo[0] = *(const v4u*)zp; zo[1] = *(const v4u*)(zp + (size_t)4 * DINP); ghv[0] = *(const f32x4*)(gh + h * 128 + c8); ghv[1] = *(const f32x4*)(gh + h * 128 + c8 + 4); }
#pragma unroll
    for (int k = 0; k < 2; ++k) { const int c2 = t256 + 256 * k, row = c2 >> 3, ch = c2 & 7; const v4u rq = *(LAS const v4u*)(QS + row * 144 + ch * 16); const float w = iwv[row]; v4u o;
#pragma unroll
        for (int e = 0; e < 4; ++e) o[e] = pk2(bf2f(rq[e] & 0xffffu) * w, bf2f(rq[e] >> 16) * w);
        *(LAS v4u*)(QW + row * 144 + ch * 16) = o; }
    {
      const int lrow = 16 * w4 + fr; const float bql = bq[lrow]; float rsum = 0.f;
      bf16x8 qf[2];
#pragma unroll
      for (int ks = 0; ks < 2; ++ks) qf[ks] = *(LAS const bf16x8*)(QS + lrow * 144 + (32 * ks + 8 * fq) * 2);
#pragma unroll
      for (int st = 0; st < 4; ++st) { f32x4 acc = {0.f, 0.f, 0.f, 0.f};
#pragma unroll
          for (int ks = 0; ks < 2; ++ks) { const bf16x8 kf = *(LAS const bf16x8*)(KS2 + (16 * st + fr) * 144 + (32 * ks + 8 * fq) * 2); acc = MFMA16(kf, qf[ks], acc); }
          const f32x4 us4 = *(LAS const f32x4*)(uu + 16 * st + 4 * fq); float val[4];
#pragma unroll
          for (int rg = 0; rg < 4; ++rg) { const int scol = 16 * st + 4 * fq + rg; const bool valid = dir == 0 ? (scol <= lrow) : (scol >= lrow);
              val[rg] = valid ? acc[rg] * fexp(bql + us4[rg]) : 0.f; rsum += val[rg]; }
          *(LAS v2u*)(SS + lrow * 144 + (16 * st + 4 * fq) * 2) = (v2u){pk2(val[0], val[1]), pk2(val[2], val[3])}; }
      float dq = 0.f;
#pragma unroll
      for (int k2 = 0; k2 < 2; ++k2) { const v4u rq = *(LAS const v4u*)(QS + lrow * 144 + (16 * fq + 8 * k2) * 2); const f32x4 n0 = *(LAS const f32x4*)(nin + 16 * fq + 8 * k2), n1 = *(LAS const f32x4*)(nin + 16 * fq + 8 * k2 + 4);
          dq += (bf2f(rq.x & 0xffffu) * n0.x + bf2f(rq.x >> 16) * n0.y) + (bf2f(rq.y & 0xffffu) * n0.z + bf2f(rq.y >> 16) * n0.w) + (bf2f(rq.z & 0xffffu) * n1.x + bf2f(rq.z >> 16) * n1.y) + (bf2f(rq.w & 0xffffu) * n1.z + bf2f(rq.w >> 16) * n1.w); }
      float rs = rsum + iwv[lrow] * dq;
      { const auto r1 = __builtin_amdgcn_permlane16_swap(__float_as_uint(rs), __float_as_uint(rs), false, false); rs = __uint_as_float(r1[0]) + __uint_as_float(r1[1]);
        const auto r2 = __builtin_amdgcn_permlane32_swap(__float_as_uint(rs), __float_as_uint(rs), false, false); rs = __uint_as_float(r2[0]) + __uint_as_float(r2[1]); }
      if (fq == 0) den[lrow] = rs; }
    __syncthreads();
    f32x4 acc[2][4];
#pragma unroll
    for (int et = 0; et < 2; ++et) { bf16x8 bv[2], bc[2];
#pragma unroll
        for (int ks = 0; ks < 2; ++ks) { bv[ks] = colfrag8(VS2, 32 * ks, 16 * (2 * w4 + et), 272, lane); bc[ks] = colfrag8(CS, 32 * ks, 16 * (2 * w4 + et), 272, lane); }
#pragma unroll
        for (int lt = 0; lt < 4; ++lt) { acc[et][lt] = (f32x4){0.f, 0.f, 0.f, 0.f};
#pragma unroll
            for (int ks = 0; ks < 2; ++ks) { const bf16x8 a1 = *(LAS const bf16x8*)(SS + (16 * lt + fr) * 144 + (32 * ks + 8 * fq) * 2); acc[et][lt] = MFMA16(bv[ks], a1, acc[et][lt]); }
#pragma unroll
            for (int ks = 0; ks < 2; ++ks) { const bf16x8 a2 = *(LAS const bf16x8*)(QW + (16 * lt + fr) * 144 + (32 * ks + 8 * fq) * 2); acc[et][lt] = MFMA16(bc[ks], a2, acc[et][lt]); } } }
#pragma unroll
    for (int lt = 0; lt < 4; ++lt) { const int lrow = 16 * lt + fr; const float inv = __builtin_amdgcn_rcpf(fmaxf(fabsf(den[lrow]), emt[lrow]));
#pragma unroll
        for (int et = 0; et < 2; ++et) acc[et][lt] = acc[et][lt] * inv; }
    __syncthreads();
    if (dir == 1) {
#pragma unroll
        for (int et = 0; et < 2; ++et)
#pragma unroll
            for (int lt = 0; lt < 4; ++lt) *(LAS f32x4*)(HM + (16 * lt + fr) * HMS + 16 * (2 * w4 + et) + 4 * fq) = acc[et][lt];
    }
    __syncthreads();
    if (dir == 0) {
#pragma unroll
        for (int et = 0; et < 2; ++et)
#pragma unroll
            for (int lt = 0; lt < 4; ++lt) { LAS f32x4* hp = (LAS f32x4*)(HM + (16 * lt + fr) * HMS + 16 * (2 * w4 + et) + 4 * fq); *hp = *hp + acc[et][lt]; }
    }
    __syncthreads();
    if (unext < NU) MC_LOAD_C(unext);
#pragma unroll
    for (int ps = 0; ps < 2; ++ps) { const int lrow = 8 * wave + 4 * ps + (lane >> 4), c8 = 8 * (lane & 15);
        const f32x4 va = *(LAS const f32x4*)(HM + lrow * HMS + c8), vb = *(LAS const f32x4*)(HM + lrow * HMS + c8 + 4);
        const float rstd = rsqrtf(row16_sum((va.x * va.x + va.y * va.y) + (va.z * va.z + va.w * va.w) + (vb.x * vb.x + vb.y * vb.y) + (vb.z * vb.z + vb.w * vb.w)) * (1.f / 128.f) + NORM_EPS);
        const v4u z = zo[ps]; const f32x4 ga = ghv[0] * rstd, gb = ghv[1] * rstd;
        v4u o; o.x = pk2(va.x * ga.x * sigmoid_fast(bf2f(z.x & 0xffffu)), va.y * ga.y * sigmoid_fast(bf2f(z.x >> 16))); o.y = pk2(va.z * ga.z * sigmoid_fast(bf2f(z.y & 0xffffu)), va.w * ga.w * sigmoid_fast(bf2f(z.y >> 16)));
        o.z = pk2(vb.x * gb.x * sigmoid_fast(bf2f(z.z & 0xffffu)), vb.y * gb.y * sigmoid_fast(bf2f(z.z >> 16))); o.w = pk2(vb.z * gb.z * sigmoid_fast(bf2f(z.w & 0xffffu)), vb.w * gb.w * sigmoid_fast(bf2f(z.w >> 16)));
        *(v4u*)(Y + (size_t)(row0 + lrow) * DM + 1536 + h * 128 + c8) = o; }
    unit = unext;
    }
#undef MC_DECODE
#undef MC_NEXT
#undef MC_LOAD_A
#undef MC_LOAD_C
}

#define MFMA32(a, b, c) __builtin_amdgcn_mfma_f32_32x32x16_bf16((a), (b), (c), 0, 0, 0)
typedef short v4i16_t __attribute__((ext_vector_type(4)));
__device__ __forceinline__ s16x4 tr_read(LAS const unsigned char* p) { return __builtin_bit_cast(s16x4, __builtin_amdgcn_ds_read_tr16_b64_v4i16((LAS v4i16_t*)p)); }
constexpr float ATT_THR = 8.f;
#define SCHED_FENCE() __builtin_amdgcn_sched_barrier(0)
constexpr int NO_MASK = 0x40000000;
template <int DQK, int KSB>
__device__ __forceinline__ void attn_scores(LAS const unsigned char* Kt, const bf16x8 (&qf)[DQK / 16], f32x16 (&p)[2], int r32, int hi) {
    constexpr int NK = DQK / 16;
    LAS const unsigned char* kp = Kt + r32 * KSB + hi * 16;
    f32x16 p0, p1;
#pragma unroll
    for (int e = 0; e < 16; ++e) { p0[e] = 0.f; p1[e] = 0.f; }
    bf16x8 kr[3][2];
#define QK_LOAD(ks) do { kr[(ks) % 3][0] = *(LAS const bf16x8*)(kp + (ks) * 32); kr[(ks) % 3][1] = *(LAS const bf16x8*)(kp + 32 * KSB + (ks) * 32); } while (0)
    QK_LOAD(0); QK_LOAD(1); SCHED_FENCE();
#pragma unroll
    for (int ks = 0; ks < NK; ++ks) {
        if (ks + 2 < NK) QK_LOAD(ks + 2);
        p0 = MFMA32(kr[ks % 3][0], qf[ks], p0); p1 = MFMA32(kr[ks % 3][1], qf[ks], p1); SCHED_FENCE();
    }
#undef QK_LOAD
    p[0] = p0; p[1] = p1;
}
template <int DV, bool MASK>
__device__ __forceinline__ void attn_softmax(f32x16 (&p)[2], f32x16 (&o)[DV / 32], float& m, float& l, float cs, int hi, int dq) {
    if (MASK) { if (__builtin_amdgcn_readfirstlane(dq) != NO_MASK) {
#pragma unroll
        for (int kvb = 0; kvb < 2; ++kvb)
#pragma unroll
            for (int e = 0; e < 16; ++e) { const int rel = dq + 32 * kvb + (e & 3) + 8 * (e >> 2) + 4 * hi; if (rel > 128 || rel < -128) p[kvb][e] = -INFINITY; } } }
    float mx;
    {
        float a0 = fmaxf(fmaxf(p[0][0], p[0][1]), p[0][2]), a1 = fmaxf(fmaxf(p[0][8], p[0][9]), p[0][10]), a2 = fmaxf(fmaxf(p[1][0], p[1][1]), p[1][2]), a3 = fmaxf(fmaxf(p[1][8], p[1][9]), p[1][10]);
        a0 = fmaxf(fmaxf(a0, p[0][3]), p[0][4]); a1 = fmaxf(fmaxf(a1, p[0][11]), p[0][12]); a2 = fmaxf(fmaxf(a2, p[1][3]), p[1][4]); a3 = fmaxf(fmaxf(a3, p[1][11]), p[1][12]);
        a0 = fmaxf(fmaxf(a0, p[0][5]), p[0][6]); a1 = fmaxf(fmaxf(a1, p[0][13]), p[0][14]); a2 = fmaxf(fmaxf(a2, p[1][5]), p[1][6]); a3 = fmaxf(fmaxf(a3, p[1][13]), p[1][14]);
        a0 = fmaxf(a0, p[0][7]); a1 = fmaxf(a1, p[0][15]); a2 = fmaxf(a2, p[1][7]); a3 = fmaxf(a3, p[1][15]);
        mx = fmaxf(fmaxf(a0, a1), fmaxf(a2, a3));
        const auto rr = __builtin_amdgcn_permlane32_swap(__float_as_uint(mx), __float_as_uint(mx), false, false);
        mx = fmaxf(__uint_as_float(rr[0]), __uint_as_float(rr[1])); }
    const float mn = fmaxf(m, mx * cs);
    if (__any(mn - m > ATT_THR)) {
        const float alpha = fexp2(m - mn); m = mn; l *= alpha;
#pragma unroll
        for (int d = 0; d < DV / 32; ++d)
#pragma unroll
            for (int e = 0; e < 16; ++e) o[d][e] *= alpha;
    }
    float ls0 = 0.f, ls1 = 0.f, ls2 = 0.f, ls3 = 0.f;
#pragma unroll
    for (int kvb = 0; kvb < 2; ++kvb)
#pragma unroll
        for (int e = 0; e < 16; e += 4) {
            const float e0 = fexp2(fmaf(p[kvb][e], cs, -m)), e1 = fexp2(fmaf(p[kvb][e + 1], cs, -m)), e2 = fexp2(fmaf(p[kvb][e + 2], cs, -m)), e3 = fexp2(fmaf(p[kvb][e + 3], cs, -m));
            p[kvb][e] = e0; p[kvb][e + 1] = e1; p[kvb][e + 2] = e2; p[kvb][e + 3] = e3; ls0 += e0; ls1 += e1; ls2 += e2; ls3 += e3; }
    l += (ls0 + ls1) + (ls2 + ls3);
}
template <int DV, int VRB>
__device__ __forceinline__ void attn_pv(LAS const unsigned char* Vt, const f32x16 (&p)[2], f32x16 (&o)[DV / 32], int vtb) {
    constexpr int ND = DV / 32;
    LAS const unsigned char* vb = Vt + vtb;
    bf16x8 pf[4];
#pragma unroll
    for (int i = 0; i < 4; ++i) { const int kvb = i >> 1, s = i & 1;
        v4u pw; pw.x = pk2(p[kvb][8 * s + 0], p[kvb][8 * s + 1]); pw.y = pk2(p[kvb][8 * s + 2], p[kvb][8 * s + 3]); pw.z = pk2(p[kvb][8 * s + 4], p[kvb][8 * s + 5]); pw.w = pk2(p[kvb][8 * s + 6], p[kvb][8 * s + 7]);
        pf[i] = __builtin_bit_cast(bf16x8, pw); }
    s16x4 va[2 * ND], vbq[2 * ND];
#define PV_LOAD(dst, i) do { _Pragma("unroll") for (int d = 0; d < ND; ++d) { LAS const unsigned char* vp = vb + (16 * (i)) * VRB + d * 64; dst[2 * d] = tr_read(vp); dst[2 * d + 1] = tr_read(vp + 8 * VRB); } } while (0)
#define PV_MMA(src, i) do { _Pragma("unroll") for (int d = 0; d < ND; ++d) { const bf16x8 vf = __builtin_shufflevector(src[2 * d], src[2 * d + 1], 0, 1, 2, 3, 4, 5, 6, 7); o[d] = MFMA32(vf, pf[i], o[d]); } } while (0)
    PV_LOAD(va, 0); SCHED_FENCE();
    PV_LOAD(vbq, 1); PV_MMA(va, 0); SCHED_FENCE();
    PV_LOAD(va, 2); PV_MMA(vbq, 1); SCHED_FENCE();
    PV_LOAD(vbq, 3); PV_MMA(va, 2); SCHED_FENCE();
    PV_MMA(vbq, 3); SCHED_FENCE();
#undef PV_LOAD
#undef PV_MMA
}
template <int DQK, int DV, int KSB, int VRB, bool MASK>
__device__ __forceinline__ void attn_tile(LAS const unsigned char* Kt, LAS const unsigned char* Vt, const bf16x8 (&qf)[DQK / 16], f32x16 (&o)[DV / 32], float& m, float& l, float cs, int r32, int hi, int vtb, int dq) {
    __builtin_amdgcn_sched_barrier(0);
    f32x16 p[2];
    attn_scores<DQK, KSB>(Kt, qf, p, r32, hi);
    attn_softmax<DV, MASK>(p, o, m, l, cs, hi, dq);
    attn_pv<DV, VRB>(Vt, p, o, vtb);
}
template <int DV>
__device__ __forceinline__ void attn_store(bf16* yrow  , const f32x16 (&o)[DV / 32], float l, int hi) {
    const float lt = l + __shfl_xor(l, 32), inv = 1.f / lt;
    unsigned char* yb = (unsigned char*)yrow + 16 * hi;
#pragma unroll
    for (int d = 0; d < DV / 32; ++d)
#pragma unroll
        for (int kk = 0; kk < 2; ++kk) {
            unsigned ax = pk2(o[d][8 * kk] * inv, o[d][8 * kk + 1] * inv), ay = pk2(o[d][8 * kk + 2] * inv, o[d][8 * kk + 3] * inv);
            unsigned bx = pk2(o[d][8 * kk + 4] * inv, o[d][8 * kk + 5] * inv), by = pk2(o[d][8 * kk + 6] * inv, o[d][8 * kk + 7] * inv);
            const auto rx = __builtin_amdgcn_permlane32_swap(ax, bx, false, false); const auto ry = __builtin_amdgcn_permlane32_swap(ay, by, false, false);
            *(v4u*)(yb + 64 * d + 32 * kk) = (v4u){rx[0], ry[0], rx[1], ry[1]};
        }
}
constexpr int MLA_KSB = 400, MLA_KT = 64 * MLA_KSB  , MLA_VRB = 320, MLA_VT = 64 * MLA_VRB  , MLA_BUF = MLA_KT + MLA_VT;
__device__ __forceinline__ void mla_unit(const bf16* QM, const bf16* KVM, const bf16* KR, bf16* Y, int b, int h, int qrow0, int ntiles, bool latent, LAS unsigned char* L, int tid) {
    const int wave = tid >> 6, lane = tid & 63, r32 = lane & 31, hi = lane >> 5;
    const int qrow = qrow0 + 32 * wave + r32;
    bf16x8 qf[12];
    { const bf16* qp = QM + (size_t)qrow * 768 + h * 192 + 8 * hi;
#pragma unroll
      for (int ks = 0; ks < 12; ++ks) qf[ks] = *(const bf16x8*)(qp + 16 * ks); }
    if (latent) {
        const int t = qrow - b * TB - CTX, prow = t >> 6, pcol = t & 63;
        int hl = hi; asm volatile("" : "+v"(hl));
#pragma unroll
        for (int j = 0; j < 8; ++j) { float cr, sr, cc, sc; rope_cs(prow, 8 * hl + j, cr, sr); rope_cs(pcol, 8 * hl + j, cc, sc);
            const float x1 = bf2f((unsigned short)qf[8][j]), x2 = bf2f((unsigned short)qf[9][j]), x3 = bf2f((unsigned short)qf[10][j]), x4 = bf2f((unsigned short)qf[11][j]);
            qf[8][j] = (short)(pk2(x1 * cr - x2 * sr, 0.f) & 0xffffu); qf[9][j] = (short)(pk2(x2 * cr + x1 * sr, 0.f) & 0xffffu);
            qf[10][j] = (short)(pk2(x3 * cc - x4 * sc, 0.f) & 0xffffu); qf[11][j] = (short)(pk2(x4 * cc + x3 * sc, 0.f) & 0xffffu); }
    }
    f32x16 o[4];
#pragma unroll
    for (int d = 0; d < 4; ++d)
#pragma unroll
        for (int e = 0; e < 16; ++e) o[d][e] = 0.f;
    float m = -INFINITY, l = 0.f;
    const float cs = 0.07216878364870322f * LOG2E;
    const unsigned kgo = (unsigned)(((tid >> 4) * 1024 + (tid & 15) * 8) * 2), klo = (unsigned)((tid >> 4) * MLA_KSB + (tid & 15) * 16);
    const unsigned rgo = (unsigned)(((tid >> 3) * 64 + (tid & 7) * 8) * 2), rlo = (unsigned)((tid >> 3) * MLA_KSB + 256 + (tid & 7) * 16);
    const unsigned vlo = (unsigned)((tid >> 4) * MLA_VRB + (tid & 15) * 16);
    const int vtb = (4 * hi + ((lane & 15) >> 2)) * MLA_VRB + (16 * ((lane >> 4) & 1) + 4 * (lane & 3)) * 2;
    const char* kvb0 = (const char*)(KVM + ((size_t)b * TB) * 1024 + h * 256);
    const char* krb0 = (const char*)(KR + ((size_t)b * TB) * 64);
    v4u kreg[3], vreg[2];
#define MLA_LOAD(t) do { const char* kb_ = kvb0 + (size_t)(t) * (64 * 1024 * 2); const char* rb_ = krb0 + (size_t)(t) * (64 * 64 * 2); \
        kreg[0] = *(const v4u*)(kb_ + kgo); kreg[1] = *(const v4u*)(kb_ + 32 * 1024 * 2 + kgo); kreg[2] = *(const v4u*)(rb_ + rgo); \
        vreg[0] = *(const v4u*)(kb_ + 256 + kgo); vreg[1] = *(const v4u*)(kb_ + 32 * 1024 * 2 + 256 + kgo); } while (0)
#define MLA_STORE(buf) do { LAS unsigned char* Kt_ = L + (buf) * MLA_BUF; LAS unsigned char* Vt_ = Kt_ + MLA_KT; \
        *(LAS v4u*)(Kt_ + klo) = kreg[0]; *(LAS v4u*)(Kt_ + 32 * MLA_KSB + klo) = kreg[1]; *(LAS v4u*)(Kt_ + rlo) = kreg[2]; \
        *(LAS v4u*)(Vt_ + vlo) = vreg[0]; *(LAS v4u*)(Vt_ + 32 * MLA_VRB + vlo) = vreg[1]; } while (0)
    const int half = wave >> 2;
    MLA_LOAD(0); MLA_STORE(0);
    if (ntiles > 1) { MLA_LOAD(1); MLA_STORE(1); }
    __syncthreads();
    if (half) __builtin_amdgcn_s_barrier();
    if (ntiles > 2) MLA_LOAD(2);
    int bcur = 0, bst = 2;
    for (int t = 0; t < ntiles; ++t) {
        LAS const unsigned char* Kt = L + bcur * MLA_BUF;
        f32x16 p[2];
        __builtin_amdgcn_sched_barrier(0);
        attn_scores<192, MLA_KSB>(Kt, qf, p, r32, hi);
        __syncthreads();
        attn_softmax<128, false>(p, o, m, l, cs, hi, 0);
        attn_pv<128, MLA_VRB>(Kt + MLA_KT, p, o, vtb);
        if (t + 2 < ntiles) { MLA_STORE(bst); if (t + 3 < ntiles) MLA_LOAD(t + 3); }
        __syncthreads();
        bcur = bcur == 2 ? 0 : bcur + 1; bst = bst == 2 ? 0 : bst + 1;
    }
    if (!half) __builtin_amdgcn_s_barrier();
#undef MLA_LOAD
#undef MLA_STORE
    attn_store<128>(Y + (size_t)qrow * DM + h * 128, o, l, hi);
}

constexpr int SWA_KSB = 144, SWA_KT = 64 * SWA_KSB  , SWA_VRB = 192, SWA_VT = 64 * SWA_VRB  , SWA_BUF = SWA_KT + SWA_VT;
__device__ __forceinline__ void swa_unit(const bf16* Z, const float* sink  , bf16* Y, int b, int g, int blk, int cblk, LAS unsigned char* L, int tid) {
    const int wave = tid >> 6, lane = tid & 63, r32 = lane & 31, hi = lane >> 5;
    const bool latent = blk >= 0;
    const int head = 8 * g + wave;
    const int qrow0 = b * TB + (latent ? CTX + 64 * blk : 64 * cblk);
    bf16x8 qf[2][4];
#pragma unroll
    for (int sb = 0; sb < 2; ++sb) { const bf16* qp = Z + (size_t)(qrow0 + 32 * sb + r32) * DINP + ZSQ + head * 64 + 8 * hi;
#pragma unroll
        for (int ks = 0; ks < 4; ++ks) qf[sb][ks] = *(const bf16x8*)(qp + 16 * ks); }
    f32x16 o[2][2];
#pragma unroll
    for (int sb = 0; sb < 2; ++sb)
#pragma unroll
        for (int d = 0; d < 2; ++d)
#pragma unroll
            for (int e = 0; e < 16; ++e) o[sb][d][e] = 0.f;
    const float sk = sink[head] * LOG2E;
    float m[2] = {sk, sk}, l[2] = {hi == 0 ? 1.f : 0.f, hi == 0 ? 1.f : 0.f};
    const float cs = 0.125f * LOG2E;
    int wlo = 0, nwin = 0;
    if (latent) { wlo = blk - 2 < 0 ? 0 : blk - 2; const int whi = blk + 2 > 127 ? 127 : blk + 2; nwin = whi - wlo + 1; }
    const int ntiles = 4 + nwin;
    const unsigned kgo = (unsigned)(((tid >> 3) * DINP + ZSK + (tid & 7) * 8) * 2), klo = (unsigned)((tid >> 3) * SWA_KSB + (tid & 7) * 16), vlo = (unsigned)((tid >> 3) * SWA_VRB + (tid & 7) * 16);
    const int vtb = (4 * hi + ((lane & 15) >> 2)) * SWA_VRB + (16 * ((lane >> 4) & 1) + 4 * (lane & 3)) * 2;
    const char* zb0 = (const char*)(Z + ((size_t)b * TB) * DINP + g * 64);
    v4u kreg, vreg;
#define SWA_ROW0(t) ((t) < 4 ? 64 * (t) : CTX + 64 * (wlo + (t) - 4))
#define SWA_LOAD(t) do { const char* zb_ = zb0 + (size_t)SWA_ROW0(t) * (DINP * 2); kreg = *(const v4u*)(zb_ + kgo); vreg = *(const v4u*)(zb_ + (ZSV - ZSK) * 2 + kgo); } while (0)
#define SWA_STORE(buf) do { LAS unsigned char* Kt_ = L + (buf) * SWA_BUF; *(LAS v4u*)(Kt_ + klo) = kreg; *(LAS v4u*)(Kt_ + SWA_KT + vlo) = vreg; } while (0)
    SWA_LOAD(0); SWA_STORE(0);
    __syncthreads();
    for (int t = 0; t < ntiles; ++t) {
        const bool more = t + 1 < ntiles;
        if (more) SWA_LOAD(t + 1);
        LAS const unsigned char* Kt = L + (t & 1) * SWA_BUF;
        const int kpos0 = 64 * (wlo + t - 4);
        const bool edge = t >= 4 && (wlo + t - 4 == blk - 2 || wlo + t - 4 == blk + 2);
#pragma unroll
        for (int sb = 0; sb < 2; ++sb) attn_tile<64, 64, SWA_KSB, SWA_VRB, true>(Kt, Kt + SWA_KT, qf[sb], o[sb], m[sb], l[sb], cs, r32, hi, vtb, edge ? kpos0 - (64 * blk + 32 * sb + r32) : NO_MASK);
        if (more) SWA_STORE((t + 1) & 1);
        __syncthreads();
    }
#undef SWA_ROW0
#undef SWA_LOAD
#undef SWA_STORE
#pragma unroll
    for (int sb = 0; sb < 2; ++sb) attn_store<64>(Y + (size_t)(qrow0 + 32 * sb + r32) * DM + 512 + head * 64, o[sb], l[sb], hi);
}

struct Args { const float* in[20]; float* out; unsigned char* ws; };
enum { IN_X = 0, IN_C, IN_CTX, IN_CCTX, IN_WMOD, IN_BMOD, IN_GN1, IN_GN2, IN_WIN, IN_GQ, IN_WUQ, IN_GKV, IN_WUKV, IN_SINK, IN_GBIAS, IN_GH, IN_WOUT, IN_W1, IN_W2, IN_GFINAL };

__global__ void __launch_bounds__(NTHR, 2) fwd_kernel(Args a) {
    extern __shared__ __attribute__((aligned(16))) unsigned char lds[];
    LAS unsigned char* L = (LAS unsigned char*)lds;
    const int tid0 = threadIdx.x;
    const int G = gridDim.x;
    for (int u = tid0; u < (LDS_BYTES - LDSCTL_OFF) / 4; u += NTHR) ((LAS unsigned*)(L + LDSCTL_OFF))[u] = 0u;
    __syncthreads();
    unsigned char* ws = a.ws;
    XcdBarrier bar = xcd_barrier_post((unsigned*)(ws + WS_CTL) + CW_BAR, (volatile LAS unsigned*)(L + MISC_OFF) + 8);

#define GRID_BAR(id_) do { XcdBarrier b2_ = bar; unsigned xx_ = bar.x; asm volatile("" : "+s"(xx_)); b2_.x = xx_; xcd_barrier(b2_); } while (0)
#define LAUNDER() int tid = tid0; asm volatile("" : "+v"(tid)); int wg = blockIdx.x; asm volatile("" : "+s"(wg)); const int lane = tid & 63, wave = __builtin_amdgcn_readfirstlane(tid >> 6), gw = wg * NWAVES + wave, NGW = G * NWAVES; (void)lane; (void)wave; (void)gw; (void)NGW
    float* MOD = (float*)(ws + WS_MOD);
    constexpr size_t WSET_STRIDE = WS_WSET1 - WS_WIN;
    bf16* X = (bf16*)(ws + WS_X); bf16* H = (bf16*)(ws + WS_H); float* SLAB = (float*)(ws + WS_SLAB);
    float *GATES = (float*)(ws + WS_GATES), *DN = (float*)(ws + WS_DN), *SC = (float*)(ws + WS_SC); bf16* DC = (bf16*)(ws + WS_DC);
    unsigned char* big = ws + WS_BIG;
    bf16 *Z = (bf16*)(big + BG_Z), *ZQN = (bf16*)(big + BG_ZQN), *ZKVN = (bf16*)(big + BG_ZKVN), *KR = (bf16*)(big + BG_KR), *QM = (bf16*)(big + BG_QM), *KVM = (bf16*)(big + BG_KVM), *Y = (bf16*)(big + BG_Y), *ACT = (bf16*)big;
    const ConvSrc csrc{a.in[IN_WIN], a.in[IN_WUQ], a.in[IN_WUKV], a.in[IN_WOUT], a.in[IN_W1], a.in[IN_W2]};

    unsigned long long* ROWSS = (unsigned long long*)(ws + WS_STAT); long long* BIAS = (long long*)(ws + WS_STAT + 3 * MiB);
    { LAUNDER(); for (int i = wg * NTHR + tid; i < (int)(5 * MiB / 8); i += G * NTHR) ROWSS[i] = 0ull;
      phase_mod(a.in[IN_C], a.in[IN_CCTX], a.in[IN_WMOD], a.in[IN_BMOD], MOD, L, wg, G, tid); }
    GRID_BAR(0);

    for (int l = 0; l < DEPTH; ++l) {
        const float* modl = MOD + (size_t)l * 5 * 12288;
        long long* biasl = BIAS + (size_t)l * 5 * BIASW;
        unsigned long long* rssA = ROWSS + (size_t)(2 * l) * MTOK;
        unsigned long long* rssB = ROWSS + (size_t)(2 * l + 1) * MTOK;
        const bool lastl = l == DEPTH - 1;
        unsigned char* wset = ws + (size_t)(l & 1) * WSET_STRIDE; unsigned char* wnext = ws + (size_t)((l + 1) & 1) * WSET_STRIDE;
        bf16 *WIN = (bf16*)(wset + WS_WIN), *WUQ = (bf16*)(wset + WS_WUQ), *WUKV = (bf16*)(wset + WS_WUKV), *WOUT = (bf16*)(wset + WS_WOUT), *W1 = (bf16*)(wset + WS_W1), *W2 = (bf16*)(wset + WS_W2);
        const ConvDst cdst{WIN, WUQ, WUKV, WOUT, W1, W2};
        const ConvDst cnext{(bf16*)(wnext + WS_WIN), (bf16*)(wnext + WS_WUQ), (bf16*)(wnext + WS_WUKV), (bf16*)(wnext + WS_WOUT), (bf16*)(wnext + WS_W1), (bf16*)(wnext + WS_W2)};
        const float* modn = MOD + (size_t)(l + 1) * 5 * 12288; long long* biasn = BIAS + (size_t)(l + 1) * 5 * BIASW;
        { LAUNDER(); LAS float* scr = (LAS float*)(L + wave * 8448); LAS float* tab = (LAS float*)(L + 8 * 8448);
          const bool g1tail = ((MTOK / 256) * (DINP / 256)) % G != 0, g4tail = ((MTOK / 256) * (DFF / 256)) % G != 0;
          const bool needA0 = l == 0 || !g1tail, needA1 = l == 0 || !g4tail;
          if (needA0 || needA1) { conv_load_tab(tab, modl, 3, tid);
              if (needA0) conv_A(csrc, cdst, l, 0, CV_A_SPLIT, gw, NGW, scr, tab, biasl, lane);
              if (needA1) { conv_A(csrc, cdst, l, CV_A_SPLIT, CV_I1, gw, NGW, scr, tab, biasl, lane); conv_B(csrc, cdst, l, 0, CV_B_SPLIT, gw, NGW, scr, lane); } }
          conv_B(csrc, cdst, l, CV_B_SPLIT, CV_I2, gw, NGW, scr, lane);
          conv_load_tab(tab, modl, 0, tid); conv_CD(csrc, cdst, l, gw, NGW, scr, tab, biasl, lane); __syncthreads(); }
        { LAUNDER();
          if (l == 0) phase_first(a.in[IN_X], a.in[IN_CTX], X, H, rssB, a.in[IN_GN1], modl, gw, NGW, lane);
          else phase_ctxfix(X, H, rssB, SLAB, MOD + (size_t)((l - 1) * 5 + 4) * 12288 + 5 * DM, a.in[IN_GN1] + l * DM, modl + (size_t)4 * 12288 + DM, gw, NGW, lane); }
        GRID_BAR(1);
        { LAUNDER(); pg8::Gemm g{H, WIN, MTOK, DINP, DM}; pg8::StaticOrder S; S.init(MTOK, DINP, DM, G, wg);
          pg8::EpiBf16<0, true, true> E{Z, DINP, GATES, rssB, biasl, BIASW};
          pg8::gemm_phase<pg8::EpiBf16<0, true, true>, pg8::StaticOrder, true, true>(L, g, S, E);
          constexpr int NU = (MTOK / 256) * (DINP / 256); const int rem = NU % G;
          if (!lastl && rem != 0 && wg >= rem) { LAS float* scr = (LAS float*)(L + wave * 8448); LAS float* tab = (LAS float*)(L + 8 * 8448);
              conv_load_tab(tab, modn, 3, tid); conv_A(csrc, cnext, l + 1, 0, CV_A_SPLIT, (wg - rem) * NWAVES + wave, (G - rem) * NWAVES, scr, tab, biasn, lane); __syncthreads(); } }
        GRID_BAR(2);
        { LAUNDER(); phase_e1(Z, ZQN, ZKVN, KR, a.in[IN_GQ] + l * 512, a.in[IN_GKV] + l * 256, wg, G, wave, lane); }
        { LAUNDER(); mlstm_a(Z, GATES, a.in[IN_GBIAS] + l * 16, DC, DN, SC, L, wg, G, tid); }
        GRID_BAR(3);
        { LAUNDER(); mlstm_scan(DC, DN, SC, wg, G, tid); }
        __syncthreads();
        { LAUNDER(); pg8::Gemm g{ZQN, WUQ, MTOK, 768, 512}; pg8::StaticOrder S; S.init(MTOK, 768, 512, G, wg);
          pg8::EpiBf16<0, false, false> E{QM, 768, nullptr, nullptr, nullptr, 0};
          pg8::gemm_phase<pg8::EpiBf16<0, false, false>, pg8::StaticOrder, true, true>(L, g, S, E); }
        { LAUNDER(); pg8::Gemm g{ZKVN, WUKV, MTOK, 1024, 256}; pg8::StaticOrder S; S.init(MTOK, 1024, 256, G, (wg + 116) % G);
          pg8::EpiBf16<0, false, false> E{KVM, 1024, nullptr, nullptr, nullptr, 0};
          pg8::gemm_phase<pg8::EpiBf16<0, false, false>, pg8::StaticOrder, true, true>(L, g, S, E); }
        GRID_BAR(4);
#ifndef ATT_SWAP_MASK
#define ATT_SWAP_MASK 4
#endif
        for (int stage = 0; stage < 2; ++stage) {
        bool mla_now; { int wgs = blockIdx.x; asm volatile("" : "+s"(wgs)); mla_now = (stage == 0) != ((wgs & ATT_SWAP_MASK) != 0); }
        if (mla_now) { LAUNDER();
          const int n_mla = lastl ? 512 : 512 + 16;
          for (int u = wg; u < n_mla; u += G) {
            if (u < 512) { const int pair = 2 * (u & 7) + (u >> 8), qb = (u >> 3) & 31, b = pair >> 2, h = pair & 3; mla_unit(QM, KVM, KR, Y, b, h, b * TB + CTX + 256 * qb, 132, true, L, tid); }
            else { const int i = u - 512, b = i >> 2, h = i & 3; mla_unit(QM, KVM, KR, Y, b, h, b * TB, 4, false, L, tid); }
          } }
        else {
        { LAUNDER();
          const int n_swa = lastl ? 1024 : 1024 + 32;
          for (int u = (wg + 64) % G; u < n_swa; u += G) {
            if (u < 1024) swa_unit(Z, a.in[IN_SINK] + l * 16, Y, u >> 8, (u >> 7) & 1, u & 127, 0, L, tid);
            else { const int i = u - 1024; swa_unit(Z, a.in[IN_SINK] + l * 16, Y, i >> 3, (i >> 2) & 1, -1, i & 3, L, tid); }
          } }
        { LAUNDER();
          mlstm_c_phase((wg + 128) % G, G, lastl, Z, GATES, a.in[IN_GBIAS] + l * 16, a.in[IN_GH] + l * 512, DC, DN, SC, Y, L, tid); }
        }
        __syncthreads();
        }
        GRID_BAR(5);
        { LAUNDER(); pg8::Gemm g{Y, WOUT, MTOK, DM, DM}; pg8::LatentOrder S; S.init(DM, DM, G, wg, lastl ? 0 : 2);
          pg8::EpiResid E{X, modl, 2 * DM, SLAB, DM / 64, H, a.in[IN_GN2] + l * DM, modl + 4 * DM, rssA};
          pg8::gemm_phase<pg8::EpiResid, pg8::LatentOrder, true, true>(L, g, S, E); }
        GRID_BAR(6);
        if (!lastl) {
            { LAUNDER(); phase_ctxfix(X, H, rssA, SLAB, modl + (size_t)4 * 12288 + 2 * DM, a.in[IN_GN2] + l * DM, modl + (size_t)4 * 12288 + 4 * DM, gw, NGW, lane); }
            GRID_BAR(7);
        }
        { LAUNDER(); pg8::Gemm g{H, W1, MTOK, DFF, DM}; pg8::LatentOrder S; S.init(DFF, DM, G, wg, lastl ? 0 : 1);
          pg8::EpiBf16<2, false, true> E{ACT, DFF, nullptr, rssA, biasl + DINP, BIASW};
          pg8::gemm_phase<pg8::EpiBf16<2, false, true>, pg8::LatentOrder, true, true>(L, g, S, E);
          constexpr int NU = (MTOK / 256) * (DFF / 256); const int rem = NU % G;
          if (!lastl && rem != 0 && wg >= rem) { LAS float* scr = (LAS float*)(L + wave * 8448); LAS float* tab = (LAS float*)(L + 8 * 8448); const int worker = (wg - rem) * NWAVES + wave, nworkers = (G - rem) * NWAVES;
              conv_load_tab(tab, modn, 3, tid); conv_A(csrc, cnext, l + 1, CV_A_SPLIT, CV_I1, worker, nworkers, scr, tab, biasn, lane); conv_B(csrc, cnext, l + 1, 0, CV_B_SPLIT, worker, nworkers, scr, lane); __syncthreads(); } }
        GRID_BAR(8);
        { LAUNDER(); pg8::Gemm g{ACT, W2, MTOK, DM, DFF}; pg8::LatentOrder S; S.init(DM, DFF, G, wg, lastl ? 0 : 2);
          pg8::EpiResid E{X, modl, 5 * DM, SLAB, DFF / 64, lastl ? nullptr : H, a.in[IN_GN1] + (l + 1) * DM, MOD + (size_t)(l + 1) * 5 * 12288 + DM, ROWSS + (size_t)(2 * l + 3) * MTOK};
          pg8::gemm_phase<pg8::EpiResid, pg8::LatentOrder, true, true>(L, g, S, E); }
        GRID_BAR(9);
    }
    { LAUNDER(); phase_final(X, a.out, a.in[IN_GFINAL], gw, NGW, lane); }
}

extern "C" void kernel_launch(void* const* d_in, const int* in_sizes, int n_in, void* d_out, int out_size, void* d_ws, size_t ws_size, hipStream_t stream) {
    static int grid = 0;
    if (grid == 0) {
        if (n_in != 20 || in_sizes[0] != NB * SEQ * DM || out_size != NB * SEQ * DM || ws_size < WS_END) {
            fprintf(stderr, "kernel_launch: unexpected shapes (n_in %d, in0 %d, out %d, ws %zu, need %zu); nothing launched\n", n_in, n_in > 0 ? in_sizes[0] : -1, out_size, ws_size, (size_t)WS_END); grid = -1; return; }
        int dev = 0, cus = 0, per_cu = 0;
        if (hipGetDevice(&dev) != hipSuccess || hipDeviceGetAttribute(&cus, hipDeviceAttributeMultiprocessorCount, dev) != hipSuccess) { fprintf(stderr, "kernel_launch: device query failed\n"); grid = -1; return; }
        if (hipFuncSetAttribute((const void*)fwd_kernel, hipFuncAttributeMaxDynamicSharedMemorySize, LDS_BYTES) != hipSuccess) { fprintf(stderr, "kernel_launch: hipFuncSetAttribute failed\n"); grid = -1; return; }
        if (hipOccupancyMaxActiveBlocksPerMultiprocessor(&per_cu, (const void*)fwd_kernel, NTHR, LDS_BYTES) != hipSuccess || per_cu < 1)
            fprintf(stderr, "kernel_launch: note: occupancy query reports %d workgroups per CU\n", per_cu);
        (void)hipGetLastError();
        grid = cus;
    }
    if (grid < 0) return;
    if (hipMemsetAsync((char*)d_ws + WS_CTL, 0, CTL_ZERO_BYTES, stream) != hipSuccess) { fprintf(stderr, "kernel_launch: memset failed\n"); return; }
    Args a{};
    for (int i = 0; i < 20; ++i) a.in[i] = (const float*)d_in[i];
    a.out = (float*)d_out; a.ws = (unsigned char*)d_ws;
    hipLaunchKernelGGL(fwd_kernel, dim3(grid), dim3(NTHR), LDS_BYTES, stream, a);
    const hipError_t le = hipPeekAtLastError();
    if (le != hipSuccess) fprintf(stderr, "kernel_launch: launch failed: %s\n", hipGetErrorName(le));
}
```

Measured before the change: 15.47 ms.

## Fuse MLA q/kv RMSNorm into in-projection and up-projection GEMM epilogues

The separate RMSNorm pass over the q and kv latents, which wrote the normalized ZQN/ZKVN buffers, is removed. Per-row sums of squares are now accumulated atomically in the in-projection GEMM epilogue for the first output column tiles. The gains g_q/g_kv are folded into the transposed up-projection weights, and the up-projection GEMMs read Z directly with a strided leading dimension and apply rstd in their epilogue. This drops a read and write of the latent activations, at the cost of extra atomics and epilogue work and fixed-point accumulation of the squared sums.

```diff
diff --git a/kernel.hip b/kernel.hip
--- a/kernel.hip
+++ b/kernel.hip
@@ -52,13 +52,13 @@
 typedef float f32x2v __attribute__((ext_vector_type(2))); typedef __bf16 bf16x2v __attribute__((ext_vector_type(2)));
 __device__ __forceinline__ unsigned pkbf(float lo, float hi) { f32x2v v = {lo, hi}; bf16x2v b = __builtin_convertvector(v, bf16x2v); return __builtin_bit_cast(unsigned, b); }
 
-template <int ACT, bool GATES, bool NORMED> struct EpiBf16 {
+template <int ACT, bool GATES, bool NORMED, int NW = 2048, bool BIASED = true> struct EpiBf16 {
     static constexpr bool PERM = true, AFTER_DRAIN = false;
-    bf16_t* O; int ldc; float* gates; const unsigned long long* rowss; const long long* bias; int ldb;
+    bf16_t* O; int ldc; float* gates; const unsigned long long* rowss; const long long* bias; int ldb; unsigned long long* rs2 = nullptr; int rs2_stride = 0;
     __device__ __forceinline__ void operator()(const f32x4 (&acc)[2][2][4][2], const Unit& u, int wr, int wc, int fr, int fq) const {
         const int row0 = u.pm * BM + wr * 64 + fr; const int col0 = u.pn * BM + wc * 32 + 8 * fq;
-        f32x4 bv[2][2];
-        if (NORMED) { const int bb = u.pm / 33, bp = (u.pm - bb * 33 == 0) ? 4 : bb; const long long* bptr = bias + (size_t)bp * ldb + col0;
+        f32x4 bv[2][2]; float tots[4];
+        if (NORMED && BIASED) { const int bb = u.pm / 33, bp = (u.pm - bb * 33 == 0) ? 4 : bb; const long long* bptr = bias + (size_t)bp * ldb + col0;
 #pragma unroll
             for (int bj = 0; bj < 2; ++bj)
 #pragma unroll
@@ -69,16 +69,23 @@
         for (int ai = 0; ai < 2; ++ai)
 #pragma unroll
             for (int m = 0; m < 4; ++m) { const int row = row0 + ai * HALF + m * 16; bf16_t* rowp = O + (size_t)row * ldc + col0;
-                float rstd = 1.f; if (NORMED) rstd = __builtin_amdgcn_rsqf((float)rowss[row] * (1.f / 2048.f / 16777216.f) + 1e-6f);
+                float rstd = 1.f; if (NORMED) rstd = __builtin_amdgcn_rsqf((float)rowss[row] * (1.f / (float)NW / 16777216.f) + 1e-6f);
+                float ssq = 0.f;
 #pragma unroll
                 for (int bj = 0; bj < 2; ++bj) { f32x4 v0 = acc[ai][bj][m][0], v1 = acc[ai][bj][m][1];
-                    if (NORMED) { v0 = v0 * rstd + bv[bj][0]; v1 = v1 * rstd + bv[bj][1]; }
+                    if (NORMED) { if (BIASED) { v0 = v0 * rstd + bv[bj][0]; v1 = v1 * rstd + bv[bj][1]; } else { v0 = v0 * rstd; v1 = v1 * rstd; } }
+                    if (GATES) ssq += ((v0[0] * v0[0] + v0[1] * v0[1]) + (v0[2] * v0[2] + v0[3] * v0[3])) + ((v1[0] * v1[0] + v1[1] * v1[1]) + (v1[2] * v1[2] + v1[3] * v1[3]));
                     if (GATES) { if (bj == 0 && u.pn == 12 && wc == 2 && fq < 2) { float* gp = gates + (size_t)row * 16 + 8 * fq; *(f32x4*)gp = v0; *(f32x4*)(gp + 4) = v1; } }
                     if (ACT == 2) {
 #pragma unroll
                         for (int e = 0; e < 4; ++e) { float a = v0[e] > 0.f ? v0[e] : 0.f; v0[e] = a * a; float b = v1[e] > 0.f ? v1[e] : 0.f; v1[e] = b * b; } }
                     u32x4 w; w.x = pkbf(v0[0], v0[1]); w.y = pkbf(v0[2], v0[3]); w.z = pkbf(v1[0], v1[1]); w.w = pkbf(v1[2], v1[3]);
-                    *(u32x4*)(rowp + bj * HALF) = w; } }
+                    *(u32x4*)(rowp + bj * HALF) = w; }
+                if (GATES) { if (u.pn < 3) {
+                    const auto r1 = __builtin_amdgcn_permlane16_swap(__float_as_uint(ssq), __float_as_uint(ssq), false, false); ssq = __uint_as_float(r1[0]) + __uint_as_float(r1[1]);
+                    const auto r2 = __builtin_amdgcn_permlane32_swap(__float_as_uint(ssq), __float_as_uint(ssq), false, false); tots[m] = __uint_as_float(r2[0]) + __uint_as_float(r2[1]);
+                    if (m == 3) { const float mine = fq == 0 ? tots[0] : fq == 1 ? tots[1] : fq == 2 ? tots[2] : tots[3];
+                        atomicAdd(rs2 + (size_t)(u.pn == 2 ? rs2_stride : 0) + (u.pm * BM + ai * HALF + wr * 64 + fq * 16 + fr), (unsigned long long)(mine * 16777216.f)); } } } }
     }
 };
 struct EpiResid {
@@ -139,18 +146,19 @@
     }
 };
 
-template <class Epi, class Sched, bool ALIGN_EPI = false, bool SP2 = false>
+template <class Epi, class Sched, bool ALIGN_EPI = false, bool SP2 = false, int LDA = 0>
 __device__ __forceinline__ void gemm_phase(PG8_LAS unsigned char* lds, const Gemm g, const Sched& S, const Epi& E) {
     int tid_l = threadIdx.x; asm volatile("" : "+v"(tid_l));
     const int tid = tid_l, wid = __builtin_amdgcn_readfirstlane(tid >> 6), lane = tid & 63, wr = wid >> 2, wc = wid & 3, fr = lane & 15, fq = lane >> 4;
-    const int K = g.K;
+    const int K = g.K; const int lda = LDA ? LDA : K;
     unsigned voffA[2], voffB[2];
 #pragma unroll
     for (int i = 0; i < 2; ++i) { int R, C; stage_rc(tid * 16 + i * 8192, R, C); const int Rb = Epi::PERM ? ((R & ~31) + perm32(R & 31)) : R;
-        voffA[i] = (unsigned)(R * K + C) * 2u; voffB[i] = (unsigned)(Rb * K + C) * 2u; }
+        voffA[i] = (unsigned)(R * lda + C) * 2u; voffB[i] = (unsigned)(Rb * K + C) * 2u; }
     const size_t kstep = (size_t)(BK * 2);
     const size_t hstep = (size_t)HALF * K * 2;
     const size_t tstep = 2 * hstep;
+    const size_t hstepA = LDA ? (size_t)HALF * LDA * 2 : hstep, tstepA = 2 * hstepA;
     const unsigned ldsw = (unsigned)wid * 1024u;
     const int aoff = lds_byte(wr * 64 + fr, fq * 8), boff = lds_byte(wc * 32 + fr, fq * 8);
 #define PG8_SA(b, h) (((b) * 2 + (h)) * HTB)
@@ -178,16 +186,16 @@
                 for (int n = 0; n < 2; ++n) acc[a][b][m][n] = (f32x4){0.f, 0.f, 0.f, 0.f};
     bf16x8 At[4][2], B0[2][2], B1[2][2];
     int nt = cur.nt;
-    const char* cA = (const char*)g.A + (size_t)cur.pm * tstep + (size_t)cur.k0 * kstep; const char* cB = (const char*)g.Bt + (size_t)cur.pn * tstep + (size_t)cur.k0 * kstep;
+    const char* cA = (const char*)g.A + (size_t)cur.pm * tstepA + (size_t)cur.k0 * kstep; const char* cB = (const char*)g.Bt + (size_t)cur.pn * tstep + (size_t)cur.k0 * kstep;
     S.a_ready(cur);
     if constexpr (SP2) {
-        PG8_STAGE(PG8_SB(0, 0), cB, voffB); PG8_STAGE(PG8_SB(0, 1), cB + hstep, voffB); PG8_STAGE(PG8_SA(0, 0), cA, voffA); PG8_STAGE(PG8_SA(0, 1), cA + hstep, voffA);
+        PG8_STAGE(PG8_SB(0, 0), cB, voffB); PG8_STAGE(PG8_SB(0, 1), cB + hstep, voffB); PG8_STAGE(PG8_SA(0, 0), cA, voffA); PG8_STAGE(PG8_SA(0, 1), cA + hstepA, voffA);
         if (wr == 1) PG8_BAR;
         PG8_WAIT_V(2); PG8_BAR;
         PG8_STAGE(PG8_SB(1, 0), cB + kstep, voffB); PG8_STAGE(PG8_SA(1, 0), cA + kstep, voffA); PG8_STAGE(PG8_SB(1, 1), cB + hstep + kstep, voffB);
         PG8_WAIT_V(6); PG8_BAR;
     } else {
-        PG8_STAGE(PG8_SB(0, 0), cB, voffB); PG8_STAGE(PG8_SA(0, 0), cA, voffA); PG8_STAGE(PG8_SB(0, 1), cB + hstep, voffB); PG8_STAGE(PG8_SA(0, 1), cA + hstep, voffA);
+        PG8_STAGE(PG8_SB(0, 0), cB, voffB); PG8_STAGE(PG8_SA(0, 0), cA, voffA); PG8_STAGE(PG8_SB(0, 1), cB + hstep, voffB); PG8_STAGE(PG8_SA(0, 1), cA + hstepA, voffA);
         if (wr == 1) PG8_BAR;
         PG8_WAIT_V(4); PG8_BAR;
         PG8_STAGE(PG8_SB(1, 0), cB + kstep, voffB); PG8_STAGE(PG8_SA(1, 0), cA + kstep, voffA); PG8_STAGE(PG8_SB(1, 1), cB + hstep + kstep, voffB);
@@ -195,7 +203,7 @@
     }
     for (;;) {
         const bool has_next = S.next(ui + 1, nxt);
-        const char* nA = has_next ? (const char*)g.A + (size_t)nxt.pm * tstep + (size_t)nxt.k0 * kstep : cA; const char* nB = has_next ? (const char*)g.Bt + (size_t)nxt.pn * tstep + (size_t)nxt.k0 * kstep : cB;
+        const char* nA = has_next ? (const char*)g.A + (size_t)nxt.pm * tstepA + (size_t)nxt.k0 * kstep : cA; const char* nB = has_next ? (const char*)g.Bt + (size_t)nxt.pn * tstep + (size_t)nxt.k0 * kstep : cB;
         for (int t = 0; t < nt; t += 2) {
             const bool last = (t == nt - 2);
             const char* a1 = cA + (size_t)(t + 1) * kstep;
@@ -203,16 +211,16 @@
             const char* a3 = a2 + kstep; const char* b3 = b2 + kstep;
             if (last && has_next) S.a_ready(nxt);
             if constexpr (SP2) {
-            PG8_LDB(B0, 0, 0); PG8_LDB(B1, 0, 1); PG8_SCHED; PG8_LDA(At, 0, 0); PG8_STAGE(PG8_SA(1, 1), a1 + hstep, voffA);
+            PG8_LDB(B0, 0, 0); PG8_LDB(B1, 0, 1); PG8_SCHED; PG8_LDA(At, 0, 0); PG8_STAGE(PG8_SA(1, 1), a1 + hstepA, voffA);
             PG8_WAIT_V(8); PG8_WAIT_L(0); PG8_BAR; PG8_MMA(0, 0, At, B0); PG8_MMA(0, 1, At, B1); PG8_BAR; PG8_SCHED;
             PG8_LDA(At, 0, 1); PG8_STAGE(PG8_SB(0, 0), b2, voffB); PG8_STAGE(PG8_SB(0, 1), b2 + hstep, voffB); PG8_STAGE(PG8_SA(0, 0), a2, voffA);
             PG8_WAIT_V(8); PG8_WAIT_L(0); PG8_BAR; PG8_MMA(1, 0, At, B0); PG8_MMA(1, 1, At, B1); PG8_BAR; PG8_SCHED;
-            PG8_LDB(B0, 1, 0); PG8_LDB(B1, 1, 1); PG8_SCHED; PG8_LDA(At, 1, 0); PG8_STAGE(PG8_SA(0, 1), a2 + hstep, voffA);
+            PG8_LDB(B0, 1, 0); PG8_LDB(B1, 1, 1); PG8_SCHED; PG8_LDA(At, 1, 0); PG8_STAGE(PG8_SA(0, 1), a2 + hstepA, voffA);
             PG8_WAIT_V(8); PG8_WAIT_L(0); PG8_BAR; PG8_MMA(0, 0, At, B0); PG8_MMA(0, 1, At, B1); PG8_BAR; PG8_SCHED;
             PG8_LDA(At, 1, 1); PG8_STAGE(PG8_SB(1, 0), b3, voffB); PG8_STAGE(PG8_SB(1, 1), b3 + hstep, voffB); PG8_STAGE(PG8_SA(1, 0), a3, voffA);
             PG8_WAIT_V(8); PG8_WAIT_L(0); PG8_BAR; PG8_MMA(1, 0, At, B0); PG8_MMA(1, 1, At, B1); PG8_BAR; PG8_SCHED;
             } else {
-            PG8_LDB(B0, 0, 0); PG8_SCHED; PG8_LDA(At, 0, 0); PG8_STAGE(PG8_SA(1, 1), a1 + hstep, voffA);
+            PG8_LDB(B0, 0, 0); PG8_SCHED; PG8_LDA(At, 0, 0); PG8_STAGE(PG8_SA(1, 1), a1 + hstepA, voffA);
             PG8_WAIT_L(8); PG8_BAR; PG8_WAIT_L(0); PG8_MMA(0, 0, At, B0); PG8_BAR; PG8_SCHED;
             PG8_LDB(B1, 0, 1); PG8_STAGE(PG8_SB(0, 0), b2, voffB);
             PG8_BAR; PG8_WAIT_L(0); PG8_MMA(0, 1, At, B1); PG8_BAR;
@@ -220,7 +228,7 @@
             PG8_BAR; PG8_WAIT_L(0); PG8_MMA(1, 0, At, B0); PG8_BAR; PG8_SCHED;
             PG8_STAGE(PG8_SB(0, 1), b2 + hstep, voffB);
             PG8_WAIT_V(6); PG8_BAR; PG8_MMA(1, 1, At, B1); PG8_BAR;
-            PG8_LDB(B0, 1, 0); PG8_SCHED; PG8_LDA(At, 1, 0); PG8_STAGE(PG8_SA(0, 1), a2 + hstep, voffA);
+            PG8_LDB(B0, 1, 0); PG8_SCHED; PG8_LDA(At, 1, 0); PG8_STAGE(PG8_SA(0, 1), a2 + hstepA, voffA);
             PG8_WAIT_L(8); PG8_BAR; PG8_WAIT_L(0); PG8_MMA(0, 0, At, B0); PG8_BAR; PG8_SCHED;
             PG8_LDB(B1, 1, 1); PG8_STAGE(PG8_SB(1, 0), b3, voffB);
             PG8_BAR; PG8_WAIT_L(0); PG8_MMA(0, 1, At, B1); PG8_BAR;
@@ -353,7 +361,8 @@
 constexpr size_t BG_Z = 0, BG_ZQN = 248 * MiB, BG_ZKVN = 281 * MiB, BG_KR = 298 * MiB, BG_QM = 303 * MiB, BG_KVM = 353 * MiB, BG_Y = 419 * MiB, BG_END = 551 * MiB;
 constexpr size_t WS_SLAB = WS_BIG + BG_END;
 constexpr size_t WS_STAT = WS_SLAB + 64 * MiB;
-constexpr size_t WS_WSET1 = WS_STAT + 5 * MiB;
+constexpr size_t WS_RS2 = WS_STAT + 5 * MiB;
+constexpr size_t WS_WSET1 = WS_STAT + 8 * MiB;
 constexpr size_t WSET_BYTES = 89 * MiB;
 constexpr size_t WS_END = WS_WSET1 + WSET_BYTES;
 constexpr int BIASW = DINP + DFF;
@@ -418,7 +427,7 @@
     }
 }
 
-__device__ __forceinline__ void transpose_item(const float* W, int K, int N, int NP, bf16* WT, LAS float* scr, int item, int lane, const LAS float* tab, long long* bias, int ldb) {
+__device__ __forceinline__ void transpose_item(const float* W, int K, int N, int NP, bf16* WT, LAS float* scr, int item, int lane, const LAS float* tab, long long* bias, int ldb, const float* kscale = nullptr) {
     const int nblk = NP / 32, kb = item / nblk, nb = item - kb * nblk, k0 = 64 * kb, n0 = 32 * nb;
     const int n = n0 + (lane & 31); const bool okn = n < N;
     float wv_[32];
@@ -426,7 +435,7 @@
 #pragma unroll
     for (int i = 0; i < 32; ++i) wv_[i] = wp[(size_t)(2 * i) * N];
 #pragma unroll
-    for (int i = 0; i < 32; ++i) { if (!okn) wv_[i] = 0.f; scr[(2 * i + (lane >> 5)) * 33 + (lane & 31)] = wv_[i]; }
+    for (int i = 0; i < 32; ++i) { if (!okn) wv_[i] = 0.f; if (kscale != nullptr) wv_[i] *= kscale[k0 + 2 * i + (lane >> 5)]; scr[(2 * i + (lane >> 5)) * 33 + (lane & 31)] = wv_[i]; }
     if (tab != nullptr) {
         const LAS float* tp = tab + k0 + (lane >> 5);
 #pragma unroll
@@ -444,7 +453,7 @@
         *(v4u*)(WT + (size_t)(n0 + nn) * K + k0 + 8 * c) = o; }
     LDS_WAIT(); asm volatile("" ::: "memory");
 }
-struct ConvSrc { const float *w_in, *w_uq, *w_ukv, *w_out, *w1, *w2; };
+struct ConvSrc { const float *w_in, *w_uq, *w_ukv, *w_out, *w1, *w2, *g_q, *g_kv; };
 struct ConvDst { bf16 *win, *wuq, *wukv, *wout, *w1, *w2; };
 constexpr int CV_I1 = (DM / 64) * (DFF / 32), CV_I2 = (DFF / 64) * (DM / 32), CV_IOUT = (DM / 64) * (DM / 32), CV_IIN = (DM / 64) * (DINP / 32), CV_IUQ = (512 / 64) * (768 / 32), CV_IUKV = (256 / 64) * (1024 / 32);
 constexpr int CV_A_SPLIT = 4352, CV_B_SPLIT = 6400;
@@ -464,8 +473,8 @@
         int r = it;
         if (r < CV_IIN) { transpose_item(s.w_in + (size_t)l * DM * DIN, DM, DIN, DINP, d.win, scr, r, lane, tab, biasl, BIASW); continue; } r -= CV_IIN;
         if (r < CV_IOUT) { transpose_item(s.w_out + (size_t)l * DM * DM, DM, DM, DM, d.wout, scr, r, lane, nullptr, nullptr, 0); continue; } r -= CV_IOUT;
-        if (r < CV_IUQ) { transpose_item(s.w_uq + (size_t)l * 512 * 768, 512, 768, 768, d.wuq, scr, r, lane, nullptr, nullptr, 0); continue; } r -= CV_IUQ;
-        transpose_item(s.w_ukv + (size_t)l * 256 * 1024, 256, 1024, 1024, d.wukv, scr, r, lane, nullptr, nullptr, 0);
+        if (r < CV_IUQ) { transpose_item(s.w_uq + (size_t)l * 512 * 768, 512, 768, 768, d.wuq, scr, r, lane, nullptr, nullptr, 0, s.g_q + l * 512); continue; } r -= CV_IUQ;
+        transpose_item(s.w_ukv + (size_t)l * 256 * 1024, 256, 1024, 1024, d.wukv, scr, r, lane, nullptr, nullptr, 0, s.g_kv + l * 256);
     }
 }
 
@@ -559,7 +568,7 @@
     *(v2u*)(dst + i0) = (v2u){pk2(o1[0], o1[1]), pk2(o1[2], o1[3])}; *(v2u*)(dst + 16 + i0) = (v2u){pk2(o2[0], o2[1]), pk2(o2[2], o2[3])};
     *(v2u*)(dst + 32 + i0) = (v2u){pk2(o3[0], o3[1]), pk2(o3[2], o3[3])}; *(v2u*)(dst + 48 + i0) = (v2u){pk2(o4[0], o4[1]), pk2(o4[2], o4[3])};
 }
-__device__ __forceinline__ void phase_e1(bf16* Z, bf16* ZQN, bf16* ZKVN, bf16* KR, const float* gq, const float* gkv, int wg, int G, int wave, int lane, bool do_rope = true) {
+__device__ __forceinline__ void phase_e1(bf16* Z, bf16* KR, int wg, int G, int wave, int lane, bool do_rope = true) {
     const int n5 = (NB * 4 * NSTEP / 2) % G, tot5 = 4 * n5 + 5 * (G - n5);
     const int c0 = wg < n5 ? 4 * wg : 4 * n5 + 5 * (wg - n5), c1 = wg + 1 < n5 ? 4 * (wg + 1) : 4 * n5 + 5 * (wg + 1 - n5);
     const int rs = (int)(((long long)MTOK * c0) / tot5), re = (int)(((long long)MTOK * c1) / tot5);
@@ -569,18 +578,6 @@
         const int r = r0 + rr * NWAVES; if (r >= re) break;
         const int b = r / TB, p = r - b * TB; const bool latent = p >= CTX && do_rope; const int t = p - CTX;
         bf16* z = Z + (size_t)r * DINP;
-        { const v4u raw = *(const v4u*)(z + ZQ + 8 * lane); float f[8]; float ss = 0.f;
-#pragma unroll
-          for (int e = 0; e < 4; ++e) { f[2 * e] = bf2f(raw[e] & 0xffffu); f[2 * e + 1] = bf2f(raw[e] >> 16); ss += f[2 * e] * f[2 * e] + f[2 * e + 1] * f[2 * e + 1]; }
-          const float rstd = rsqrtf(wave_sum(ss) * (1.f / 512.f) + NORM_EPS);
-          const f32x4 g0 = *(const f32x4*)(gq + 8 * lane), g1 = *(const f32x4*)(gq + 8 * lane + 4);
-          v4u o; o.x = pk2(f[0] * rstd * g0.x, f[1] * rstd * g0.y); o.y = pk2(f[2] * rstd * g0.z, f[3] * rstd * g0.w); o.z = pk2(f[4] * rstd * g1.x, f[5] * rstd * g1.y); o.w = pk2(f[6] * rstd * g1.z, f[7] * rstd * g1.w);
-          *(v4u*)(ZQN + (size_t)r * 512 + 8 * lane) = o; }
-        { const v2u raw = *(const v2u*)(z + ZKV + 4 * lane); float f[4] = {bf2f(raw.x & 0xffffu), bf2f(raw.x >> 16), bf2f(raw.y & 0xffffu), bf2f(raw.y >> 16)};
-          const float ss = (f[0] * f[0] + f[1] * f[1]) + (f[2] * f[2] + f[3] * f[3]);
-          const float rstd = rsqrtf(wave_sum(ss) * (1.f / 256.f) + NORM_EPS);
-          const f32x4 g0 = *(const f32x4*)(gkv + 4 * lane);
-          *(v2u*)(ZKVN + (size_t)r * 256 + 4 * lane) = (v2u){pk2(f[0] * rstd * g0.x, f[1] * rstd * g0.y), pk2(f[2] * rstd * g0.z, f[3] * rstd * g0.w)}; }
         if (latent) {
             const int prow = t >> 6, pcol = t & 63, i0 = 4 * (lane & 3);
             float cr[4], sr[4], cc[4], sc[4];
@@ -1069,10 +1066,10 @@
     float *GATES = (float*)(ws + WS_GATES), *DN = (float*)(ws + WS_DN), *SC = (float*)(ws + WS_SC); bf16* DC = (bf16*)(ws + WS_DC);
     unsigned char* big = ws + WS_BIG;
     bf16 *Z = (bf16*)(big + BG_Z), *ZQN = (bf16*)(big + BG_ZQN), *ZKVN = (bf16*)(big + BG_ZKVN), *KR = (bf16*)(big + BG_KR), *QM = (bf16*)(big + BG_QM), *KVM = (bf16*)(big + BG_KVM), *Y = (bf16*)(big + BG_Y), *ACT = (bf16*)big;
-    const ConvSrc csrc{a.in[IN_WIN], a.in[IN_WUQ], a.in[IN_WUKV], a.in[IN_WOUT], a.in[IN_W1], a.in[IN_W2]};
+    const ConvSrc csrc{a.in[IN_WIN], a.in[IN_WUQ], a.in[IN_WUKV], a.in[IN_WOUT], a.in[IN_W1], a.in[IN_W2], a.in[IN_GQ], a.in[IN_GKV]};
 
     unsigned long long* ROWSS = (unsigned long long*)(ws + WS_STAT); long long* BIAS = (long long*)(ws + WS_STAT + 3 * MiB);
-    { LAUNDER(); for (int i = wg * NTHR + tid; i < (int)(5 * MiB / 8); i += G * NTHR) ROWSS[i] = 0ull;
+    { LAUNDER(); for (int i = wg * NTHR + tid; i < (int)(8 * MiB / 8); i += G * NTHR) ROWSS[i] = 0ull;
       phase_mod(a.in[IN_C], a.in[IN_CCTX], a.in[IN_WMOD], a.in[IN_BMOD], MOD, L, wg, G, tid); }
     GRID_BAR(0);
 
@@ -1081,6 +1078,7 @@
         long long* biasl = BIAS + (size_t)l * 5 * BIASW;
         unsigned long long* rssA = ROWSS + (size_t)(2 * l) * MTOK;
         unsigned long long* rssB = ROWSS + (size_t)(2 * l + 1) * MTOK;
+        unsigned long long* rs2 = (unsigned long long*)(ws + WS_RS2) + (size_t)(2 * l) * MTOK;
         const bool lastl = l == DEPTH - 1;
         unsigned char* wset = ws + (size_t)(l & 1) * WSET_STRIDE; unsigned char* wnext = ws + (size_t)((l + 1) & 1) * WSET_STRIDE;
         bf16 *WIN = (bf16*)(wset + WS_WIN), *WUQ = (bf16*)(wset + WS_WUQ), *WUKV = (bf16*)(wset + WS_WUKV), *WOUT = (bf16*)(wset + WS_WOUT), *W1 = (bf16*)(wset + WS_W1), *W2 = (bf16*)(wset + WS_W2);
@@ -1100,23 +1098,23 @@
           else phase_ctxfix(X, H, rssB, SLAB, MOD + (size_t)((l - 1) * 5 + 4) * 12288 + 5 * DM, a.in[IN_GN1] + l * DM, modl + (size_t)4 * 12288 + DM, gw, NGW, lane); }
         GRID_BAR(1);
         { LAUNDER(); pg8::Gemm g{H, WIN, MTOK, DINP, DM}; pg8::StaticOrder S; S.init(MTOK, DINP, DM, G, wg);
-          pg8::EpiBf16<0, true, true> E{Z, DINP, GATES, rssB, biasl, BIASW};
+          pg8::EpiBf16<0, true, true> E{Z, DINP, GATES, rssB, biasl, BIASW, rs2, MTOK};
           pg8::gemm_phase<pg8::EpiBf16<0, true, true>, pg8::StaticOrder, true, true>(L, g, S, E);
           constexpr int NU = (MTOK / 256) * (DINP / 256); const int rem = NU % G;
           if (!lastl && rem != 0 && wg >= rem) { LAS float* scr = (LAS float*)(L + wave * 8448); LAS float* tab = (LAS float*)(L + 8 * 8448);
               conv_load_tab(tab, modn, 3, tid); conv_A(csrc, cnext, l + 1, 0, CV_A_SPLIT, (wg - rem) * NWAVES + wave, (G - rem) * NWAVES, scr, tab, biasn, lane); __syncthreads(); } }
         GRID_BAR(2);
-        { LAUNDER(); phase_e1(Z, ZQN, ZKVN, KR, a.in[IN_GQ] + l * 512, a.in[IN_GKV] + l * 256, wg, G, wave, lane); }
+        { LAUNDER(); phase_e1(Z, KR, wg, G, wave, lane); }
         { LAUNDER(); mlstm_a(Z, GATES, a.in[IN_GBIAS] + l * 16, DC, DN, SC, L, wg, G, tid); }
         GRID_BAR(3);
         { LAUNDER(); mlstm_scan(DC, DN, SC, wg, G, tid); }
         __syncthreads();
-        { LAUNDER(); pg8::Gemm g{ZQN, WUQ, MTOK, 768, 512}; pg8::StaticOrder S; S.init(MTOK, 768, 512, G, wg);
-          pg8::EpiBf16<0, false, false> E{QM, 768, nullptr, nullptr, nullptr, 0};
-          pg8::gemm_phase<pg8::EpiBf16<0, false, false>, pg8::StaticOrder, true, true>(L, g, S, E); }
-        { LAUNDER(); pg8::Gemm g{ZKVN, WUKV, MTOK, 1024, 256}; pg8::StaticOrder S; S.init(MTOK, 1024, 256, G, (wg + 116) % G);
-          pg8::EpiBf16<0, false, false> E{KVM, 1024, nullptr, nullptr, nullptr, 0};
-          pg8::gemm_phase<pg8::EpiBf16<0, false, false>, pg8::StaticOrder, true, true>(L, g, S, E); }
+        { LAUNDER(); pg8::Gemm g{Z + ZQ, WUQ, MTOK, 768, 512}; pg8::StaticOrder S; S.init(MTOK, 768, 512, G, wg);
+          pg8::EpiBf16<0, false, true, 512, false> E{QM, 768, nullptr, rs2, nullptr, 0};
+          pg8::gemm_phase<pg8::EpiBf16<0, false, true, 512, false>, pg8::StaticOrder, true, true, DINP>(L, g, S, E); }
+        { LAUNDER(); pg8::Gemm g{Z + ZKV, WUKV, MTOK, 1024, 256}; pg8::StaticOrder S; S.init(MTOK, 1024, 256, G, (wg + 116) % G);
+          pg8::EpiBf16<0, false, true, 256, false> E{KVM, 1024, nullptr, rs2 + MTOK, nullptr, 0};
+          pg8::gemm_phase<pg8::EpiBf16<0, false, true, 256, false>, pg8::StaticOrder, true, true, DINP>(L, g, S, E); }
         GRID_BAR(4);
 #ifndef ATT_SWAP_MASK
 #define ATT_SWAP_MASK 4
```

Result: no change. 15.38 ms (-0.6%).
